# Kernel tuning notes

Hardware: AMD Instinct MI355X
Metric: run time of the kernel (lower is better)

Reference implementation:

```python
"""Hybrid bidirectional encoder trunk (2 layers) applied to two request groups that share the same weights.

Inputs:  x_prompt (BATCH, SEQ, D_MODEL), x_sample (DEC_BATCH, DEC_SEQ, D_MODEL),
         mem_prompt (BATCH, MEM_LEN, D_MODEL), mem_sample (DEC_BATCH, MEM_LEN, D_MODEL), weights.
Outputs: y_prompt (BATCH, SEQ, D_MODEL), y_sample (DEC_BATCH, DEC_SEQ, D_MODEL).
Per layer:
  x += W_out [ NA2D heads | short gated conv channels | windowed GQA+sink heads ] (W_in rmsnorm(x))
  x += CrossAttn(rmsnorm(x), rmsnorm(mem))
  x += PEER(rmsnorm(x))
then one final rmsnorm.
"""
import jax
import jax.numpy as jnp
from jax import lax
import numpy as np

D_MODEL = 1024
BATCH = 2
SEQ = 8192
DEPTH = 2
DEC_BATCH = 8
DEC_SEQ = 8192

GRID_W = 64
HEAD_DIM = 64
NA_HEADS = 6
NA_WIN_H = 8
NA_WIN_W = 16
NA_DIM = NA_HEADS * HEAD_DIM
SC_DIM = 256
SC_WIDTH = 3
SWA_HEADS = 6
SWA_KV_HEADS = 2
SWA_GROUP = SWA_HEADS // SWA_KV_HEADS
SWA_WINDOW = 128
SWA_BLOCK = 128
SWA_DIM = SWA_HEADS * HEAD_DIM
SWA_KV_DIM = SWA_KV_HEADS * HEAD_DIM
T5_BUCKETS = 32
T5_MAX_DIST = 128
MIX_DIM = NA_DIM + SC_DIM + SWA_DIM
IN_SPLITS = (NA_DIM, NA_DIM, NA_DIM, SC_DIM, SC_DIM, SC_DIM, SWA_DIM, SWA_KV_DIM, SWA_KV_DIM)
IN_DIM = 3 * NA_DIM + 3 * SC_DIM + SWA_DIM + 2 * SWA_KV_DIM
MEM_LEN = 256
XA_HEADS = 4
XA_HEAD_DIM = 128
XA_DIM = XA_HEADS * XA_HEAD_DIM
PEER_HEADS = 8
PEER_NKEYS = 128
PEER_EXPERTS = PEER_NKEYS * PEER_NKEYS
PEER_TOPK = 16
PEER_KEY_DIM = 256
PEER_HALF = PEER_KEY_DIM // 2
PEER_CHUNK = 128
RMS_EPS = 1e-6
NEG_INF = -1e30


def rmsnorm(x, g):
    xf = x.astype(jnp.float32)
    y = xf * lax.rsqrt(jnp.mean(xf * xf, axis=-1, keepdims=True) + RMS_EPS)
    return (y * g.astype(jnp.float32)).astype(x.dtype)


def t5_bucket(rel):
    nb = T5_BUCKETS // 2
    max_exact = nb // 2
    ret = (rel > 0).astype(np.int32) * nb
    n = np.abs(rel)
    large = max_exact + (np.log(np.maximum(n, 1) / max_exact) / np.log(T5_MAX_DIST / max_exact) * (nb - max_exact)).astype(np.int32)
    large = np.minimum(large, nb - 1)
    return (ret + np.where(n < max_exact, n, large)).astype(np.int32)


def neighborhood_attention(q, k, v, rpb):
    b, s = q.shape[0], q.shape[1]
    rows = s // GRID_W
    kh = min(NA_WIN_H, rows)
    grid = lambda t: t.reshape(b, rows, GRID_W, NA_HEADS, HEAD_DIM)
    qg, kg, vg = grid(q), grid(k), grid(v)
    col = np.arange(GRID_W)
    col_start = np.clip(col - NA_WIN_W // 2, 0, GRID_W - NA_WIN_W)
    col_idx = col_start[:, None] + np.arange(NA_WIN_W)[None, :]
    dc_idx = col_idx - col[:, None] + (NA_WIN_W - 1)
    scale = HEAD_DIM ** -0.5

    def row_block(r):
        r0 = jnp.clip(r - kh // 2, 0, rows - kh)
        rows_idx = r0 + jnp.arange(kh)
        k_r = jnp.take(kg, rows_idx, axis=1)[:, :, col_idx]
        v_r = jnp.take(vg, rows_idx, axis=1)[:, :, col_idx]
        q_r = lax.dynamic_index_in_dim(qg, r, axis=1, keepdims=False)
        logits = jnp.einsum("bchd,bicjhd->bhcij", q_r, k_r).astype(jnp.float32) * scale
        dr_idx = rows_idx - r + (NA_WIN_H - 1)
        bias = rpb[dr_idx[None, :, None], dc_idx[:, None, :]]
        logits = logits + jnp.transpose(bias, (3, 0, 1, 2)).astype(jnp.float32)
        p = jax.nn.softmax(logits.reshape(b, NA_HEADS, GRID_W, kh * NA_WIN_W), axis=-1).reshape(logits.shape)
        return jnp.einsum("bhcij,bicjhd->bchd", p.astype(v.dtype), v_r)

    out = lax.map(row_block, jnp.arange(rows))
    return jnp.transpose(out, (1, 0, 2, 3, 4)).reshape(b, s, NA_DIM)


def short_conv_mixer(gate_b, gate_c, hx, w):
    u = gate_c * hx
    half = SC_WIDTH // 2
    s = u.shape[1]
    up = jnp.pad(u, ((0, 0), (half, half), (0, 0)))
    y = up[:, 0:s] * w[0]
    for tap in range(1, SC_WIDTH):
        y = y + up[:, tap:tap + s] * w[tap]
    return gate_b * y


def window_gqa(q, k, v, bias_off, sink):
    b, s = q.shape[0], q.shape[1]
    blk = SWA_BLOCK
    nb = s // blk
    qb = q.reshape(b, nb, blk, SWA_KV_HEADS, SWA_GROUP, HEAD_DIM)
    pad = ((0, 0), (blk, blk), (0, 0), (0, 0))
    kp = jnp.pad(k, pad).reshape(b, nb + 2, blk, SWA_KV_HEADS, HEAD_DIM)
    vp = jnp.pad(v, pad).reshape(b, nb + 2, blk, SWA_KV_HEADS, HEAD_DIM)
    kband = jnp.concatenate([kp[:, :-2], kp[:, 1:-1], kp[:, 2:]], axis=2)
    vband = jnp.concatenate([vp[:, :-2], vp[:, 1:-1], vp[:, 2:]], axis=2)
    logits = jnp.einsum("bnqhgd,bnjhd->bnhgqj", qb, kband).astype(jnp.float32) * (HEAD_DIM ** -0.5)
    a = np.arange(blk)[:, None]
    j = np.arange(3 * blk)[None, :]
    off = j - blk - a
    in_win = np.abs(off) <= SWA_WINDOW
    key_pos = (np.arange(nb)[:, None] - 1) * blk + np.arange(3 * blk)[None, :]
    valid = (key_pos >= 0) & (key_pos < s)
    mask = in_win[None, :, :] & valid[:, None, :]
    bias = bias_off[np.clip(off + SWA_WINDOW, 0, 2 * SWA_WINDOW)]
    bias = jnp.transpose(bias.reshape(blk, 3 * blk, SWA_KV_HEADS, SWA_GROUP), (2, 3, 0, 1)).astype(jnp.float32)
    logits = jnp.where(mask[None, :, None, None], logits + bias[None, None], NEG_INF)
    sk = sink.astype(jnp.float32).reshape(1, 1, SWA_KV_HEADS, SWA_GROUP, 1, 1)
    m = jnp.maximum(jnp.max(logits, axis=-1, keepdims=True), sk)
    p = jnp.exp(logits - m)
    p = p / (jnp.sum(p, axis=-1, keepdims=True) + jnp.exp(sk - m))
    out = jnp.einsum("bnhgqj,bnjhd->bnqhgd", p.astype(v.dtype), vband)
    return out.reshape(b, s, SWA_DIM)


def mem_cross_attention(xn, memn, wq, wk, wv, wo):
    b, s = xn.shape[0], xn.shape[1]
    m = memn.shape[1]
    q = (xn @ wq).reshape(b, s, XA_HEADS, XA_HEAD_DIM)
    k = (memn @ wk).reshape(b, m, XA_HEADS, XA_HEAD_DIM)
    v = (memn @ wv).reshape(b, m, XA_HEADS, XA_HEAD_DIM)
    logits = jnp.einsum("bshd,bmhd->bhsm", q, k).astype(jnp.float32) * (XA_HEAD_DIM ** -0.5)
    p = jax.nn.softmax(logits, axis=-1)
    o = jnp.einsum("bhsm,bmhd->bshd", p.astype(v.dtype), v).reshape(b, s, XA_DIM)
    return o @ wo


def peer_ffn(xn, wq, subkeys, u, v):
    b, s, d = xn.shape
    xt = xn.reshape(-1, PEER_CHUNK, d)

    def chunk(xc):
        q = (xc @ wq).reshape(PEER_CHUNK, PEER_HEADS, 2, PEER_HALF)
        scores = jnp.einsum("thpe,hpne->thpn", q, subkeys)
        top_s, top_i = lax.top_k(scores, PEER_TOPK)
        cand = top_s[:, :, 0, :, None] + top_s[:, :, 1, None, :]
        cand_idx = top_i[:, :, 0, :, None] * PEER_NKEYS + top_i[:, :, 1, None, :]
        cand = cand.reshape(PEER_CHUNK, PEER_HEADS, PEER_TOPK * PEER_TOPK)
        cand_idx = cand_idx.reshape(PEER_CHUNK, PEER_HEADS, PEER_TOPK * PEER_TOPK)
        best_s, best_pos = lax.top_k(cand, PEER_TOPK)
        expert = jnp.take_along_axis(cand_idx, best_pos, axis=-1)
        gate = jax.nn.softmax(best_s.astype(jnp.float32), axis=-1)
        act = jax.nn.gelu(jnp.einsum("thkd,td->thk", u[expert], xc).astype(jnp.float32), approximate=False)
        w = (gate * act).astype(xc.dtype)
        return jnp.einsum("thk,thkd->td", w, v[expert])

    return lax.map(chunk, xt).reshape(b, s, d)


def encoder_trunk(x, mem, norm_mix_g, w_in, na_rpb, conv_w, swa_sink, t5_bias, w_out,
                  norm_xa_g, norm_mem_g, w_xq, w_xk, w_xv, w_xo,
                  norm_ffn_g, peer_wq, peer_subkeys, peer_u, peer_v, final_g):
    b, s = x.shape[0], x.shape[1]
    offsets = np.arange(-SWA_WINDOW, SWA_WINDOW + 1)
    bias_off = t5_bias[t5_bucket(offsets)]
    split_at = [int(i) for i in np.cumsum(IN_SPLITS)[:-1]]
    for l in range(DEPTH):
        h = rmsnorm(x, norm_mix_g[l])
        z = h @ w_in[l]
        na_q, na_k, na_v, sc_b, sc_c, sc_h, sw_q, sw_k, sw_v = jnp.split(z, split_at, axis=-1)
        y_na = neighborhood_attention(na_q.reshape(b, s, NA_HEADS, HEAD_DIM),
                                      na_k.reshape(b, s, NA_HEADS, HEAD_DIM),
                                      na_v.reshape(b, s, NA_HEADS, HEAD_DIM), na_rpb[l])
        y_sc = short_conv_mixer(sc_b, sc_c, sc_h, conv_w[l])
        y_sw = window_gqa(sw_q.reshape(b, s, SWA_HEADS, HEAD_DIM),
                          sw_k.reshape(b, s, SWA_KV_HEADS, HEAD_DIM),
                          sw_v.reshape(b, s, SWA_KV_HEADS, HEAD_DIM), bias_off, swa_sink[l])
        x = x + jnp.concatenate([y_na, y_sc, y_sw], axis=-1) @ w_out[l]
        x = x + mem_cross_attention(rmsnorm(x, norm_xa_g[l]), rmsnorm(mem, norm_mem_g[l]),
                                    w_xq[l], w_xk[l], w_xv[l], w_xo[l])
        x = x + peer_ffn(rmsnorm(x, norm_ffn_g[l]), peer_wq[l], peer_subkeys[l], peer_u[l], peer_v[l])
    return rmsnorm(x, final_g)


def setup_inputs(seed: int = 0) -> dict:
    key = jax.random.key(seed)
    ks = jax.random.split(key, 24)
    f32 = jnp.float32
    nrm = lambda k, shape, scale: jax.random.normal(k, shape, f32) * scale
    gain = lambda k, shape: 1.0 + 0.02 * jax.random.normal(k, shape, f32)
    return {
        "x_prompt": nrm(ks[0], (BATCH, SEQ, D_MODEL), 1.0),
        "x_sample": nrm(ks[1], (DEC_BATCH, DEC_SEQ, D_MODEL), 1.0),
        "mem_prompt": nrm(ks[2], (BATCH, MEM_LEN, D_MODEL), 1.0),
        "mem_sample": nrm(ks[3], (DEC_BATCH, MEM_LEN, D_MODEL), 1.0),
        "norm_mix_g": gain(ks[4], (DEPTH, D_MODEL)),
        "w_in": nrm(ks[5], (DEPTH, D_MODEL, IN_DIM), D_MODEL ** -0.5),
        "na_rpb": nrm(ks[6], (DEPTH, 2 * NA_WIN_H - 1, 2 * NA_WIN_W - 1, NA_HEADS), 0.1),
        "conv_w": nrm(ks[7], (DEPTH, SC_WIDTH, SC_DIM), SC_WIDTH ** -0.5),
        "swa_sink": nrm(ks[8], (DEPTH, SWA_HEADS), 0.5),
        "t5_bias": nrm(ks[9], (T5_BUCKETS, SWA_HEADS), 0.1),
        "w_out": nrm(ks[10], (DEPTH, MIX_DIM, D_MODEL), MIX_DIM ** -0.5),
        "norm_xa_g": gain(ks[11], (DEPTH, D_MODEL)),
        "norm_mem_g": gain(ks[12], (DEPTH, D_MODEL)),
        "w_xq": nrm(ks[13], (DEPTH, D_MODEL, XA_DIM), D_MODEL ** -0.5),
        "w_xk": nrm(ks[14], (DEPTH, D_MODEL, XA_DIM), D_MODEL ** -0.5),
        "w_xv": nrm(ks[15], (DEPTH, D_MODEL, XA_DIM), D_MODEL ** -0.5),
        "w_xo": nrm(ks[16], (DEPTH, XA_DIM, D_MODEL), XA_DIM ** -0.5),
        "norm_ffn_g": gain(ks[17], (DEPTH, D_MODEL)),
        "peer_wq": nrm(ks[18], (DEPTH, D_MODEL, PEER_HEADS * PEER_KEY_DIM), D_MODEL ** -0.5),
        "peer_subkeys": nrm(ks[19], (DEPTH, PEER_HEADS, 2, PEER_NKEYS, PEER_HALF), PEER_HALF ** -0.5),
        "peer_u": nrm(ks[20], (DEPTH, PEER_EXPERTS, D_MODEL), D_MODEL ** -0.5),
        "peer_v": nrm(ks[21], (DEPTH, PEER_EXPERTS, D_MODEL), D_MODEL ** -0.5),
        "final_g": gain(ks[22], (D_MODEL,)),
    }


def reference(x_prompt, x_sample, mem_prompt, mem_sample, norm_mix_g, w_in, na_rpb, conv_w,
              swa_sink, t5_bias, w_out, norm_xa_g, norm_mem_g, w_xq, w_xk, w_xv, w_xo,
              norm_ffn_g, peer_wq, peer_subkeys, peer_u, peer_v, final_g):
    y_prompt = encoder_trunk(x_prompt, mem_prompt, norm_mix_g, w_in, na_rpb, conv_w, swa_sink, t5_bias, w_out,
                             norm_xa_g, norm_mem_g, w_xq, w_xk, w_xv, w_xo,
                             norm_ffn_g, peer_wq, peer_subkeys, peer_u, peer_v, final_g)
    y_sample = encoder_trunk(x_sample, mem_sample, norm_mix_g, w_in, na_rpb, conv_w, swa_sink, t5_bias, w_out,
                             norm_xa_g, norm_mem_g, w_xq, w_xk, w_xv, w_xo,
                             norm_ffn_g, peer_wq, peer_subkeys, peer_u, peer_v, final_g)
    return (y_prompt, y_sample)
```

## Files before the change

### kernel.hip

```cpp
#include <hip/hip_runtime.h>
#include <hip/hip_cooperative_groups.h>
#include <cstdio>
#include <cstdint>
namespace cg = cooperative_groups;

#ifndef ONE_LAUNCH
#define ONE_LAUNCH 1
#endif

#define DI __device__ __forceinline__
typedef unsigned short bf16_t;
typedef short bf16x8 __attribute__((ext_vector_type(8)));
typedef short s16x4 __attribute__((ext_vector_type(4)));
typedef float f32x16 __attribute__((ext_vector_type(16)));
typedef float f32x4 __attribute__((ext_vector_type(4)));
typedef float f32x2 __attribute__((ext_vector_type(2)));
typedef unsigned u32x4 __attribute__((ext_vector_type(4)));
typedef unsigned u32x2 __attribute__((ext_vector_type(2)));
typedef __bf16 bf2_t __attribute__((ext_vector_type(2)));

constexpr int T = 81920, DM = 1024, SEQ = 8192;
constexpr int IN_DIM = 2560;
constexpr float LOG2E = 1.4426950408889634f;
constexpr float RMS_EPS = 1e-6f;
constexpr int NPHASE = 17;

constexpr int Z_NAQ = 0, Z_NAK = 384, Z_NAV = 768, Z_SCB = 1152, Z_SCC = 1408, Z_SCH = 1664, Z_SWQ = 1920, Z_SWK = 2304, Z_SWV = 2432;

__device__ const unsigned char T5TAB[257] = {
15,15,15,15,15,15,15,15,15,15,15,15,15,15,15,15,15,15,15,15,15,15,15,15,15,15,15,15,15,15,15,15,15,15,15,15,15,15,14,14,14,14,14,14,14,14,14,14,14,14,14,14,14,14,14,14,14,14,14,14,14,14,14,14,14,13,13,13,13,13,13,13,13,13,13,13,13,13,13,13,13,13,13,12,12,12,12,12,12,12,12,12,12,12,12,12,12,11,11,11,11,11,11,11,11,11,10,10,10,10,10,10,10,9,9,9,9,8,8,8,8,7,6,5,4,3,2,1,0,17,18,19,20,21,22,23,24,24,24,24,25,25,25,25,26,26,26,26,26,26,26,27,27,27,27,27,27,27,27,27,28,28,28,28,28,28,28,28,28,28,28,28,28,28,29,29,29,29,29,29,29,29,29,29,29,29,29,29,29,29,29,29,30,30,30,30,30,30,30,30,30,30,30,30,30,30,30,30,30,30,30,30,30,30,30,30,30,30,30,31,31,31,31,31,31,31,31,31,31,31,31,31,31,31,31,31,31,31,31,31,31,31,31,31,31,31,31,31,31,31,31,31,31,31,31,31,31};
__device__ const unsigned char PAIRTAB[64] = {
0x00,0x01,0x02,0x03,0x04,0x05,0x06,0x07,0x08,0x09,0x0a,0x0b,0x0c,0x0d,0x0e,0x0f,
0x10,0x11,0x12,0x13,0x14,0x15,0x16,0x17,
0x20,0x21,0x22,0x23,0x24,
0x30,0x31,0x32,0x33,
0x40,0x41,0x42,
0x50,0x51,0x60,0x61,0x70,0x71,
0x80,0x90,0xa0,0xb0,0xc0,0xd0,0xe0,0xf0,
0,0,0,0,0,0,0,0,0,0,0,0,0,0};

struct Params {
  const float* x_prompt; const float* x_sample; const float* mem_prompt; const float* mem_sample;
  const float* norm_mix_g; const float* w_in; const float* na_rpb; const float* conv_w; const float* swa_sink; const float* t5_bias;
  const float* w_out; const float* norm_xa_g; const float* norm_mem_g; const float* w_xq; const float* w_xk; const float* w_xv; const float* w_xo;
  const float* norm_ffn_g; const float* peer_wq; const float* peer_subkeys; const float* peer_u; const float* peer_v; const float* final_g;
  float* x;
  unsigned char* ws;
};
constexpr size_t OFF_Z = 0;
constexpr size_t OFF_Q = 0;
constexpr size_t OFF_O = (size_t)T * 512 * 2;
constexpr size_t OFF_TOPS = (size_t)T * 1024 * 2;
constexpr size_t OFF_YMIX = OFF_Z + (size_t)T * IN_DIM * 2;
constexpr size_t OFF_WIN = OFF_YMIX + (size_t)T * DM * 2;
constexpr size_t OFF_WOUT = OFF_WIN + (size_t)2 * 2560 * 1024 * 2;
constexpr size_t OFF_WXQ = OFF_WOUT + (size_t)2 * 1024 * 1024 * 2;
constexpr size_t OFF_WXKV = OFF_WXQ + (size_t)2 * 512 * 1024 * 2;
constexpr size_t OFF_WXO = OFF_WXKV + (size_t)2 * 1024 * 1024 * 2;
constexpr size_t OFF_WPQ = OFF_WXO + (size_t)2 * 1024 * 512 * 2;
constexpr size_t OFF_SUBK = OFF_WPQ + (size_t)2 * 2048 * 1024 * 2;
constexpr size_t OFF_PU = OFF_SUBK + (size_t)2 * 8 * 2 * 128 * 128 * 2;
constexpr size_t OFF_PV = OFF_PU + (size_t)2 * 16384 * 1024 * 2;
constexpr size_t OFF_MEMKV = OFF_PV + (size_t)2 * 16384 * 1024 * 2;
constexpr size_t WS_NEED = OFF_MEMKV + (size_t)2 * 2560 * 1024 * 2;

DI unsigned pk2(float a, float b) { f32x2 v = {a, b}; return __builtin_bit_cast(unsigned, __builtin_convertvector(v, bf2_t)); }
DI bf16_t bf1(float a) { return (bf16_t)(pk2(a, 0.f) & 0xffffu); }
DI float bf_lo(unsigned u) { return __uint_as_float(u << 16); }
DI float bf_hi(unsigned u) { return __uint_as_float(u & 0xffff0000u); }
#define MFMA32(a, b, c) __builtin_amdgcn_mfma_f32_32x32x16_bf16((a), (b), (c), 0, 0, 0)
DI int crow(int i, int h) { return (i & 3) + 8 * (i >> 2) + 4 * h; }
DI int tid() { int t = threadIdx.x; asm volatile("" : "+v"(t)); return t; }
template <int CTRL> DI float dpp(float v) { return __int_as_float(__builtin_amdgcn_update_dpp(0, __float_as_int(v), CTRL, 0xf, 0xf, true)); }
DI float xor16(float v) { return __int_as_float(__builtin_amdgcn_ds_swizzle(__float_as_int(v), 0x401F)); }
DI float xor32(float v, int lane) { return __int_as_float(__builtin_amdgcn_ds_bpermute((lane ^ 32) << 2, __float_as_int(v))); }
DI float row_sum(float v) { v += dpp<0xB1>(v); v += dpp<0x4E>(v); v += dpp<0x141>(v); v += dpp<0x140>(v); return v; }
DI float wave_sum(float v, int lane) { v = row_sum(v); v += xor16(v); v += xor32(v, lane); return v; }
DI float rdlane_f(float v, int l) { return __int_as_float(__builtin_amdgcn_readlane(__float_as_int(v), l)); }

constexpr int LDT = 72;
constexpr int GEMM_BUF = 128 * LDT;
constexpr int SMEM_RSTD = 4 * GEMM_BUF * 2;
constexpr int SMEM_BYTES = SMEM_RSTD + 512;

template <bool AF32>
DI void gemm_tile(const void* __restrict__ Ap, int lda, const bf16_t* __restrict__ Bp, int K, unsigned char* smem, f32x16 (&acc)[2][2]) {
  bf16_t* As = (bf16_t*)smem; bf16_t* Bs = As + 2 * GEMM_BUF; float* rs = (float*)(smem + SMEM_RSTD);
  const int t = tid(), lane = t & 63, wid = t >> 6, wm = wid >> 1, wn = wid & 1, r = lane & 31, h = lane >> 5;
#pragma unroll
  for (int a = 0; a < 2; ++a)
#pragma unroll
    for (int b = 0; b < 2; ++b)
#pragma unroll
      for (int i = 0; i < 16; ++i) acc[a][b][i] = 0.f;
  f32x4 af[8]; u32x4 ab[4]; u32x4 bb[4]; float ss[8];
#pragma unroll
  for (int i = 0; i < 8; ++i) ss[i] = 0.f;
  const int nk = K >> 6;
  const unsigned voA = AF32 ? (unsigned)(((t >> 4) * lda + (t & 15) * 4) * 4) : (unsigned)(((t >> 3) * lda + (t & 7) * 8) * 2);
  const unsigned voB = (unsigned)(((t >> 3) * K + (t & 7) * 8) * 2);
  const char* Ac = (const char*)Ap; const char* Bc = (const char*)Bp;
#define GEMM_LDG(kt) { \
    if constexpr (AF32) { _Pragma("unroll") for (int i = 0; i < 8; ++i) af[i] = *(const f32x4*)(Ac + ((size_t)(16 * i) * lda + (kt) * 64) * 4 + voA); } \
    else { _Pragma("unroll") for (int i = 0; i < 4; ++i) ab[i] = *(const u32x4*)(Ac + ((size_t)(32 * i) * lda + (kt) * 64) * 2 + voA); } \
    _Pragma("unroll") for (int i = 0; i < 4; ++i) bb[i] = *(const u32x4*)(Bc + ((size_t)(32 * i) * K + (kt) * 64) * 2 + voB); }
#define GEMM_STS(buf) { \
    bf16_t* a_ = As + (buf) * GEMM_BUF; bf16_t* b_ = Bs + (buf) * GEMM_BUF; \
    if constexpr (AF32) { _Pragma("unroll") for (int i = 0; i < 8; ++i) { f32x4 v = af[i]; ss[i] += v.x * v.x + v.y * v.y + v.z * v.z + v.w * v.w; \
        u32x2 pk = {pk2(v.x, v.y), pk2(v.z, v.w)}; *(u32x2*)(a_ + ((t >> 4) + 16 * i) * LDT + (t & 15) * 4) = pk; } } \
    else { _Pragma("unroll") for (int i = 0; i < 4; ++i) *(u32x4*)(a_ + ((t >> 3) + 32 * i) * LDT + (t & 7) * 8) = ab[i]; } \
    _Pragma("unroll") for (int i = 0; i < 4; ++i) *(u32x4*)(b_ + ((t >> 3) + 32 * i) * LDT + (t & 7) * 8) = bb[i]; }
  GEMM_LDG(0);
  GEMM_STS(0);
  __syncthreads();
#pragma unroll 1
  for (int kt = 0; kt < nk; ++kt) {
    const int cur = kt & 1;
    if (kt + 1 < nk) GEMM_LDG(kt + 1);
    {
      const bf16_t* a = As + cur * GEMM_BUF + (64 * wm + r) * LDT + 8 * h;
      const bf16_t* b = Bs + cur * GEMM_BUF + (64 * wn + r) * LDT + 8 * h;
#pragma unroll
      for (int ks = 0; ks < 4; ++ks) {
        const bf16x8 a0 = *(const bf16x8*)(a + 16 * ks), a1 = *(const bf16x8*)(a + 32 * LDT + 16 * ks);
        const bf16x8 b0 = *(const bf16x8*)(b + 16 * ks), b1 = *(const bf16x8*)(b + 32 * LDT + 16 * ks);
        acc[0][0] = MFMA32(a0, b0, acc[0][0]); acc[0][1] = MFMA32(a0, b1, acc[0][1]);
        acc[1][0] = MFMA32(a1, b0, acc[1][0]); acc[1][1] = MFMA32(a1, b1, acc[1][1]);
      }
    }
    if (kt + 1 < nk) GEMM_STS(cur ^ 1);
    __syncthreads();
  }
#undef GEMM_LDG
#undef GEMM_STS
  if constexpr (AF32) {
#pragma unroll
    for (int i = 0; i < 8; ++i) {
      float s = ss[i];
      s = row_sum(s);
      if ((t & 15) == 0) rs[(t >> 4) + 16 * i] = rsqrtf(s * (1.0f / 1024.0f) + RMS_EPS);
    }
    __syncthreads();
  }
}

template <int LDC>
DI void epi_bf16_scaled(const f32x16 (&acc)[2][2], unsigned char* smem, bf16_t* C) {
  const float* rs = (const float*)(smem + SMEM_RSTD);
  const int t = tid(), lane = t & 63, wid = t >> 6, wm = wid >> 1, wn = wid & 1, r = lane & 31, h = lane >> 5;
  bf16_t* ct = (bf16_t*)smem + (64 * wm + 4 * h) * 136 + 64 * wn + r;
  const float* rsw = rs + 64 * wm + 4 * h;
#pragma unroll
  for (int mi = 0; mi < 2; ++mi)
#pragma unroll
    for (int i = 0; i < 16; ++i) {
      const int rowc = 32 * mi + (i & 3) + 8 * (i >> 2);
      const float sc = rsw[rowc];
#pragma unroll
      for (int ni = 0; ni < 2; ++ni) ct[rowc * 136 + 32 * ni] = bf1(acc[mi][ni][i] * sc);
    }
  __syncthreads();
  const bf16_t* cs = (const bf16_t*)smem + (t >> 4) * 136 + 8 * (t & 15);
  char* cg_ = (char*)C; const unsigned vo = (unsigned)(((t >> 4) * LDC + 8 * (t & 15)) * 2);
#pragma unroll
  for (int j = 0; j < 8; ++j) *(u32x4*)(cg_ + (size_t)(16 * j) * LDC * 2 + vo) = *(const u32x4*)(cs + 16 * j * 136);
  __syncthreads();
}
DI void epi_resid(const f32x16 (&acc)[2][2], unsigned char* smem, float* X) {
  const int t = tid(), lane = t & 63, wid = t >> 6, wm = wid >> 1, wn = wid & 1, r = lane & 31, h = lane >> 5;
  float* ct = (float*)smem + (64 * wm + 4 * h) * 132 + 64 * wn + r;
#pragma unroll
  for (int mi = 0; mi < 2; ++mi)
#pragma unroll
    for (int i = 0; i < 16; ++i) {
      const int rowc = 32 * mi + (i & 3) + 8 * (i >> 2);
#pragma unroll
      for (int ni = 0; ni < 2; ++ni) ct[rowc * 132 + 32 * ni] = acc[mi][ni][i];
    }
  __syncthreads();
  const float* cs = (const float*)smem + (t >> 5) * 132 + 4 * (t & 31);
  char* xg = (char*)X; const unsigned vo = (unsigned)(((t >> 5) * DM + 4 * (t & 31)) * 4);
#pragma unroll
  for (int j = 0; j < 16; ++j) {
    f32x4* px = (f32x4*)(xg + (size_t)(8 * j) * DM * 4 + vo);
    const f32x4 a = *(const f32x4*)(cs + 8 * j * 132);
    *px = *px + a;
  }
  __syncthreads();
}

template <int D, class F>
DI void attn_tile(const bf16_t* Ks, const bf16_t* Vt, const bf16x8 (&qf)[D / 16], f32x16 (&o)[D / 32], float& m, float& l, F fn, int r, int h, int lane) {
  f32x16 s;
#pragma unroll
  for (int i = 0; i < 16; ++i) s[i] = 0.f;
#pragma unroll
  for (int ks = 0; ks < D / 16; ++ks) { const bf16x8 a = *(const bf16x8*)(Ks + r * (D + 8) + 16 * ks + 8 * h); s = MFMA32(a, qf[ks], s); }
  float mx = -INFINITY;
#pragma unroll
  for (int i = 0; i < 16; ++i) { s[i] = fn(s[i], i); mx = fmaxf(mx, s[i]); }
  mx = fmaxf(mx, xor32(mx, lane));
  const float mn = fmaxf(m, mx);
  const float alpha = __builtin_amdgcn_exp2f(m - mn);
  m = mn;
  float sum = 0.f;
#pragma unroll
  for (int i = 0; i < 16; ++i) { s[i] = __builtin_amdgcn_exp2f(s[i] - mn); sum += s[i]; }
  l = l * alpha + sum;
#pragma unroll
  for (int dt = 0; dt < D / 32; ++dt)
#pragma unroll
    for (int i = 0; i < 16; ++i) o[dt][i] *= alpha;
  bf16x8 pf[2];
#pragma unroll
  for (int s2 = 0; s2 < 2; ++s2) {
    u32x4 pk = {pk2(s[8 * s2], s[8 * s2 + 1]), pk2(s[8 * s2 + 2], s[8 * s2 + 3]), pk2(s[8 * s2 + 4], s[8 * s2 + 5]), pk2(s[8 * s2 + 6], s[8 * s2 + 7])};
    pf[s2] = __builtin_bit_cast(bf16x8, pk);
  }
#pragma unroll
  for (int dt = 0; dt < D / 32; ++dt)
#pragma unroll
    for (int s2 = 0; s2 < 2; ++s2) {
      const bf16_t* vp = Vt + (32 * dt + r) * 40 + 16 * s2 + 4 * h;
      const s16x4 lo = *(const s16x4*)vp, hi = *(const s16x4*)(vp + 8);
      const bf16x8 a = __builtin_shufflevector(lo, hi, 0, 1, 2, 3, 4, 5, 6, 7);
      o[dt] = MFMA32(a, pf[s2], o[dt]);
    }
}
DI void vt_store(bf16_t* Vt, u32x4 v, int c8, int kk) {
#pragma unroll
  for (int e = 0; e < 8; ++e) Vt[(8 * c8 + e) * 40 + kk] = (bf16_t)((v[e >> 1] >> (16 * (e & 1))) & 0xffffu);
}
template <int ND>
DI void attn_out(const f32x16 (&o)[ND], float l, bf16_t* yp, int h, int lane) {
  const float lt = l + xor32(l, lane);
  const float inv = 1.0f / lt;
#pragma unroll
  for (int dt = 0; dt < ND; ++dt)
#pragma unroll
    for (int g = 0; g < 4; ++g) {
      u32x2 v = {pk2(o[dt][4 * g] * inv, o[dt][4 * g + 1] * inv), pk2(o[dt][4 * g + 2] * inv, o[dt][4 * g + 3] * inv)};
      *(u32x2*)(yp + 32 * dt + 8 * g + 4 * h) = v;
    }
}

constexpr int AT64_BUF = 32 * 72 + 64 * 40;
DI void swa_item(const Params& p, int l, int item, unsigned char* smem) {
  const int t = tid(), lane = t & 63, w = t >> 6, r = lane & 31, h = lane >> 5;
  const int head = item % 6, n = (item / 6) & 63, b = item / 384, hkv = head / 3;
  bf16_t* st = (bf16_t*)smem;
  float* bt = (float*)(smem + 2 * AT64_BUF * 2);
  __syncthreads();
  for (int i = t; i < 257; i += 256) bt[i] = p.t5_bias[T5TAB[i] * 6 + head] * LOG2E;
  const size_t tok0 = (size_t)b * SEQ;
  const int q0 = n * 128 + 32 * w;
  bf16x8 qf[4];
  { const bf16_t* qp = ((bf16_t*)(p.ws + OFF_Z)) + (tok0 + q0 + r) * IN_DIM + Z_SWQ + head * 64 + 8 * h;
#pragma unroll
    for (int ks = 0; ks < 4; ++ks) qf[ks] = *(const bf16x8*)(qp + 16 * ks); }
  f32x16 o[2];
#pragma unroll
  for (int dt = 0; dt < 2; ++dt)
#pragma unroll
    for (int i = 0; i < 16; ++i) o[dt][i] = 0.f;
  float m = p.swa_sink[l * 6 + head] * LOG2E, lsum = (h == 0) ? 1.f : 0.f;
  const int kt_lo = (n == 0) ? 4 : 0, kt_hi = (n == 63) ? 8 : 12;
  const int kk = t >> 3, c8 = t & 7;
  const bf16_t* kbase = ((bf16_t*)(p.ws + OFF_Z)) + (tok0 + (size_t)(n * 128 + kk)) * IN_DIM + Z_SWK + hkv * 64 + 8 * c8;
  u32x4 kr, vr;
  { const bf16_t* kp = kbase + (ptrdiff_t)(32 * kt_lo - 128) * IN_DIM; kr = *(const u32x4*)kp; vr = *(const u32x4*)(kp + 128); }
  *(u32x4*)(st + kk * 72 + 8 * c8) = kr; vt_store(st + 32 * 72, vr, c8, kk);
  __syncthreads();
  const float sc2 = 0.125f * LOG2E;
  for (int kt = kt_lo; kt < kt_hi; ++kt) {
    const int cur = (kt - kt_lo) & 1;
    if (kt + 1 < kt_hi) { const bf16_t* kp = kbase + (ptrdiff_t)(32 * (kt + 1) - 128) * IN_DIM; kr = *(const u32x4*)kp; vr = *(const u32x4*)(kp + 128); }
    if (kt >= w && kt <= w + 8) {
      const int kb = 32 * kt - 128 - 32 * w - r + 4 * h;
      attn_tile<64>(st + cur * AT64_BUF, st + cur * AT64_BUF + 32 * 72, qf, o, m, lsum,
        [&](float sv, int i) { const int oi = kb + (i & 3) + 8 * (i >> 2) + 128; const bool ok = (unsigned)oi <= 256u; const float bias = bt[ok ? oi : 0]; return ok ? sv * sc2 + bias : -INFINITY; }, r, h, lane);
    }
    if (kt + 1 < kt_hi) { bf16_t* sb = st + (cur ^ 1) * AT64_BUF; *(u32x4*)(sb + kk * 72 + 8 * c8) = kr; vt_store(sb + 32 * 72, vr, c8, kk); }
    __syncthreads();
  }
  attn_out<2>(o, lsum, ((bf16_t*)(p.ws + OFF_YMIX)) + (tok0 + q0 + r) * DM + 640 + head * 64, h, lane);
}

DI void na_item(const Params& p, int l, int item, unsigned char* smem) {
  const int t = tid(), lane = t & 63, w = t >> 6, r = lane & 31, h = lane >> 5;
  const int hp = item % 3, rr = (item / 3) & 127, b = item / 384;
  const int hh = w >> 1, qh = w & 1, head = 2 * hp + hh;
  bf16_t* st = (bf16_t*)smem;
  constexpr int NBUF = 2 * AT64_BUF;
  float* bt = (float*)(smem + 2 * NBUF * 2);
  __syncthreads();
  for (int i = t; i < 930; i += 256) { const int e = i % 465, hsel = i / 465; bt[i] = p.na_rpb[((size_t)l * 465 + e) * 6 + 2 * hp + hsel] * LOG2E; }
  const size_t tok0 = (size_t)b * SEQ;
  const int r0 = min(max(rr - 4, 0), 120);
  const int c = 32 * qh + r;
  bf16x8 qf[4];
  { const bf16_t* qp = ((bf16_t*)(p.ws + OFF_Z)) + (tok0 + rr * 64 + c) * IN_DIM + Z_NAQ + head * 64 + 8 * h;
#pragma unroll
    for (int ks = 0; ks < 4; ++ks) qf[ks] = *(const bf16x8*)(qp + 16 * ks); }
  f32x16 o[2];
#pragma unroll
  for (int dt = 0; dt < 2; ++dt)
#pragma unroll
    for (int i = 0; i < 16; ++i) o[dt][i] = 0.f;
  float m = -1e30f, lsum = 0.f;
  const int kk = t >> 3, c8 = t & 7;
  const bf16_t* kbase = ((bf16_t*)(p.ws + OFF_Z)) + (tok0 + (size_t)((r0 + (kk >> 4)) * 64 + (kk & 15))) * IN_DIM + Z_NAK + (2 * hp) * 64 + 8 * c8;
  u32x4 k0r, k1r, v0r, v1r;
#define NA_LDG(kt) { const bf16_t* kp = kbase + (size_t)(((kt) >> 2) * 128 + ((kt) & 3) * 16) * IN_DIM; \
    k0r = *(const u32x4*)kp; k1r = *(const u32x4*)(kp + 64); v0r = *(const u32x4*)(kp + 384); v1r = *(const u32x4*)(kp + 448); }
#define NA_STS(buf) { bf16_t* sb = st + (buf) * NBUF; *(u32x4*)(sb + kk * 72 + 8 * c8) = k0r; *(u32x4*)(sb + AT64_BUF + kk * 72 + 8 * c8) = k1r; \
    vt_store(sb + 32 * 72, v0r, c8, kk); vt_store(sb + AT64_BUF + 32 * 72, v1r, c8, kk); }
  NA_LDG(0);
  NA_STS(0);
  __syncthreads();
  const float sc2 = 0.125f * LOG2E;
  const int c0 = min(max(c - 8, 0), 48);
  const float* bth = bt + hh * 465;
  for (int kt = 0; kt < 16; ++kt) {
    const int cur = kt & 1;
    if (kt + 1 < 16) NA_LDG(kt + 1);
    const int rp = kt >> 2, cb = kt & 3;
    if (cb >= qh && cb <= qh + 2) {
      const bf16_t* sb = st + cur * NBUF + hh * AT64_BUF;
      const int drb = r0 + 2 * rp - rr + 7;
      const int kcb = 16 * cb;
      attn_tile<64>(sb, sb + 32 * 72, qf, o, m, lsum,
        [&](float sv, int i) { const int kq = (i & 3) + 8 * (i >> 2) + 4 * h; const int kcol = kcb + (kq & 15); const int dr = drb + (kq >> 4);
          const bool ok = (kcol >= c0) && (kcol < c0 + 16); const int bi = dr * 31 + (kcol - c + 15); const float bias = bth[ok ? bi : 0];
          return ok ? sv * sc2 + bias : -INFINITY; }, r, h, lane);
    }
    if (kt + 1 < 16) NA_STS(cur ^ 1);
    __syncthreads();
  }
#undef NA_LDG
#undef NA_STS
  attn_out<2>(o, lsum, ((bf16_t*)(p.ws + OFF_YMIX)) + (tok0 + rr * 64 + c) * DM + head * 64, h, lane);
}

DI void conv_item(const Params& p, int l, int item) {
  const int t = tid();
  const size_t tok = (size_t)item * 8 + (t >> 5);
  const int c8 = t & 31, pos = (int)(tok & (SEQ - 1));
  const bf16_t* zr = ((bf16_t*)(p.ws + OFF_Z)) + tok * IN_DIM + 8 * c8;
  const u32x4 bv = *(const u32x4*)(zr + Z_SCB);
  const u32x4 cc = *(const u32x4*)(zr + Z_SCC), hc = *(const u32x4*)(zr + Z_SCH);
  u32x4 cm = {0, 0, 0, 0}, hm = {0, 0, 0, 0}, cp = {0, 0, 0, 0}, hpv = {0, 0, 0, 0};
  if (pos > 0) { cm = *(const u32x4*)(zr - IN_DIM + Z_SCC); hm = *(const u32x4*)(zr - IN_DIM + Z_SCH); }
  if (pos < SEQ - 1) { cp = *(const u32x4*)(zr + IN_DIM + Z_SCC); hpv = *(const u32x4*)(zr + IN_DIM + Z_SCH); }
  const float* cw = p.conv_w + (size_t)l * 3 * 256 + 8 * c8;
  float y[8];
#pragma unroll
  for (int e = 0; e < 8; ++e) {
    const int wd = e >> 1;
    const float fb = (e & 1) ? bf_hi(bv[wd]) : bf_lo(bv[wd]);
    const float um = ((e & 1) ? bf_hi(cm[wd]) : bf_lo(cm[wd])) * ((e & 1) ? bf_hi(hm[wd]) : bf_lo(hm[wd]));
    const float uc = ((e & 1) ? bf_hi(cc[wd]) : bf_lo(cc[wd])) * ((e & 1) ? bf_hi(hc[wd]) : bf_lo(hc[wd]));
    const float up = ((e & 1) ? bf_hi(cp[wd]) : bf_lo(cp[wd])) * ((e & 1) ? bf_hi(hpv[wd]) : bf_lo(hpv[wd]));
    y[e] = fb * (um * cw[e] + uc * cw[256 + e] + up * cw[512 + e]);
  }
  u32x4 ov = {pk2(y[0], y[1]), pk2(y[2], y[3]), pk2(y[4], y[5]), pk2(y[6], y[7])};
  *(u32x4*)(((bf16_t*)(p.ws + OFF_YMIX)) + tok * DM + 384 + 8 * c8) = ov;
}

constexpr int AT128_BUF = 32 * 136 + 128 * 40;
DI void xattn_item(const Params& p, int l, int item, unsigned char* smem) {
  const int t = tid(), lane = t & 63, w = t >> 6, r = lane & 31, h = lane >> 5;
  const int qt = item & 63, head = (item >> 6) & 3, b = item >> 8;
  bf16_t* st = (bf16_t*)smem;
  const size_t tok = (size_t)b * SEQ + qt * 128 + 32 * w + r;
  bf16x8 qf[8];
  { const bf16_t* qp = ((bf16_t*)(p.ws + OFF_Q)) + tok * 512 + head * 128 + 8 * h;
#pragma unroll
    for (int ks = 0; ks < 8; ++ks) qf[ks] = *(const bf16x8*)(qp + 16 * ks); }
  f32x16 o[4];
#pragma unroll
  for (int dt = 0; dt < 4; ++dt)
#pragma unroll
    for (int i = 0; i < 16; ++i) o[dt][i] = 0.f;
  float m = -1e30f, lsum = 0.f;
  const int kk = t >> 4, c8 = t & 15;
  const bf16_t* kbase = ((bf16_t*)(p.ws + OFF_MEMKV)) + ((size_t)l * 2560 + (size_t)b * 256 + kk) * 1024 + head * 128 + 8 * c8;
  u32x4 k0r, k1r, v0r, v1r;
#define XA_LDG(kt) { const bf16_t* kp = kbase + (size_t)(32 * (kt)) * 1024; \
    k0r = *(const u32x4*)kp; k1r = *(const u32x4*)(kp + 16 * 1024); v0r = *(const u32x4*)(kp + 512); v1r = *(const u32x4*)(kp + 16 * 1024 + 512); }
#define XA_STS(buf) { bf16_t* sb = st + (buf) * AT128_BUF; *(u32x4*)(sb + kk * 136 + 8 * c8) = k0r; *(u32x4*)(sb + (kk + 16) * 136 + 8 * c8) = k1r; \
    vt_store(sb + 32 * 136, v0r, c8, kk); vt_store(sb + 32 * 136, v1r, c8, kk + 16); }
  __syncthreads();
  XA_LDG(0);
  XA_STS(0);
  __syncthreads();
  const float sc2 = 0.08838834764831845f * LOG2E;
  for (int kt = 0; kt < 8; ++kt) {
    const int cur = kt & 1;
    if (kt + 1 < 8) XA_LDG(kt + 1);
    { const bf16_t* sb = st + cur * AT128_BUF;
      attn_tile<128>(sb, sb + 32 * 136, qf, o, m, lsum, [&](float sv, int) { return sv * sc2; }, r, h, lane); }
    if (kt + 1 < 8) XA_STS(cur ^ 1);
    __syncthreads();
  }
#undef XA_LDG
#undef XA_STS
  attn_out<4>(o, lsum, ((bf16_t*)(p.ws + OFF_O)) + tok * 512 + head * 128, h, lane);
}

DI void transpose_job(const float* __restrict__ src, int K, int N, const float* __restrict__ g, bf16_t* __restrict__ dst, unsigned char* smem) {
  float* tl = (float*)smem;
  const int tn = N / 64, ntile = (K / 64) * tn, t = threadIdx.x;
  for (int tile = blockIdx.x; tile < ntile; tile += gridDim.x) {
    const int k0 = (tile / tn) * 64, n0 = (tile % tn) * 64;
    __syncthreads();
#pragma unroll 4
    for (int i = 0; i < 16; ++i) { const int kk = (t >> 6) + 4 * i; float v = src[(size_t)(k0 + kk) * N + n0 + (t & 63)]; if (g) v *= g[k0 + kk]; tl[kk * 65 + (t & 63)] = v; }
    __syncthreads();
#pragma unroll 4
    for (int i = 0; i < 16; ++i) { const int nn = (t >> 6) + 4 * i; dst[(size_t)(n0 + nn) * K + k0 + (t & 63)] = bf1(tl[(t & 63) * 65 + nn]); }
  }
}
DI void convert_job(const float* __restrict__ src, bf16_t* __restrict__ dst, size_t n4) {
  for (size_t i = (size_t)blockIdx.x * 256 + threadIdx.x; i < n4; i += (size_t)gridDim.x * 256) {
    const f32x4 v = ((const f32x4*)src)[i];
    u32x2 o = {pk2(v.x, v.y), pk2(v.z, v.w)};
    ((u32x2*)dst)[i] = o;
  }
}

constexpr float F8_SCALE = 64.0f, F8_INV = 1.0f / 64.0f;
DI unsigned pk4_fp8(f32x4 v) {
  int w = 0;
  w = __builtin_amdgcn_cvt_pk_fp8_f32(v.x * F8_SCALE, v.y * F8_SCALE, w, false);
  w = __builtin_amdgcn_cvt_pk_fp8_f32(v.z * F8_SCALE, v.w * F8_SCALE, w, true);
  return (unsigned)w;
}
DI void convert_fp8_job(const float* __restrict__ src, unsigned char* __restrict__ dst, size_t n16) {
  for (size_t i = (size_t)blockIdx.x * 256 + threadIdx.x; i < n16; i += (size_t)gridDim.x * 256) {
    const f32x4* s = (const f32x4*)src + 4 * i;
    u32x4 o = {pk4_fp8(s[0]), pk4_fp8(s[1]), pk4_fp8(s[2]), pk4_fp8(s[3])};
    ((u32x4*)dst)[i] = o;
  }
}

DI void phase_prologue(const Params& p, unsigned char* smem) {
  { const size_t n4p = (size_t)16384 * 256, n4 = (size_t)T * 256;
    for (size_t i = (size_t)blockIdx.x * 256 + threadIdx.x; i < n4; i += (size_t)gridDim.x * 256)
      ((f32x4*)p.x)[i] = (i < n4p) ? ((const f32x4*)p.x_prompt)[i] : ((const f32x4*)p.x_sample)[i - n4p]; }
  for (int l = 0; l < 2; ++l) {
    transpose_job(p.w_in + (size_t)l * 1024 * 2560, 1024, 2560, p.norm_mix_g + l * 1024, ((bf16_t*)(p.ws + OFF_WIN)) + (size_t)l * 2560 * 1024, smem);
    transpose_job(p.w_out + (size_t)l * 1024 * 1024, 1024, 1024, nullptr, ((bf16_t*)(p.ws + OFF_WOUT)) + (size_t)l * 1024 * 1024, smem);
    transpose_job(p.w_xq + (size_t)l * 1024 * 512, 1024, 512, p.norm_xa_g + l * 1024, ((bf16_t*)(p.ws + OFF_WXQ)) + (size_t)l * 512 * 1024, smem);
    transpose_job(p.w_xk + (size_t)l * 1024 * 512, 1024, 512, p.norm_mem_g + l * 1024, ((bf16_t*)(p.ws + OFF_WXKV)) + (size_t)l * 1024 * 1024, smem);
    transpose_job(p.w_xv + (size_t)l * 1024 * 512, 1024, 512, p.norm_mem_g + l * 1024, ((bf16_t*)(p.ws + OFF_WXKV)) + (size_t)l * 1024 * 1024 + (size_t)512 * 1024, smem);
    transpose_job(p.w_xo + (size_t)l * 512 * 1024, 512, 1024, nullptr, ((bf16_t*)(p.ws + OFF_WXO)) + (size_t)l * 1024 * 512, smem);
    transpose_job(p.peer_wq + (size_t)l * 1024 * 2048, 1024, 2048, p.norm_ffn_g + l * 1024, ((bf16_t*)(p.ws + OFF_WPQ)) + (size_t)l * 2048 * 1024, smem);
  }
  convert_job(p.peer_subkeys, ((bf16_t*)(p.ws + OFF_SUBK)), (size_t)2 * 8 * 2 * 128 * 128 / 4);
  convert_fp8_job(p.peer_u, (unsigned char*)(p.ws + OFF_PU), (size_t)2 * 16384 * 1024 / 16);
  convert_fp8_job(p.peer_v, (unsigned char*)(p.ws + OFF_PV), (size_t)2 * 16384 * 1024 / 16);
}

#define TILE_WALK(NT, MT8) const int nx_ = gridDim.x >> 3, xcd_ = blockIdx.x & 7; \
  for (int j_ = blockIdx.x >> 3; j_ < (MT8) * (NT); j_ += nx_) { const int mt = (j_ / (NT)) * 8 + xcd_, nt = j_ % (NT);

DI void phase_in_gemm(const Params& p, int l, unsigned char* smem) {
  f32x16 acc[2][2];
  { TILE_WALK(20, 80)
    gemm_tile<true>(p.x + (size_t)mt * 128 * DM, DM, ((bf16_t*)(p.ws + OFF_WIN)) + ((size_t)l * 2560 + nt * 128) * 1024, 1024, smem, acc);
    epi_bf16_scaled<IN_DIM>(acc, smem, ((bf16_t*)(p.ws + OFF_Z)) + (size_t)mt * 128 * IN_DIM + nt * 128);
  } }
  if (l == 0) {
    for (int j = blockIdx.x; j < 20 * 8 * 2; j += gridDim.x) {
      const int ll = j / 160, mt = (j % 160) >> 3, nt = j & 7, b = mt >> 1;
      const float* A = (b < 2 ? p.mem_prompt + (size_t)b * 256 * DM : p.mem_sample + (size_t)(b - 2) * 256 * DM) + (size_t)(mt & 1) * 128 * DM;
      gemm_tile<true>(A, DM, ((bf16_t*)(p.ws + OFF_WXKV)) + ((size_t)ll * 1024 + nt * 128) * 1024, 1024, smem, acc);
      epi_bf16_scaled<1024>(acc, smem, ((bf16_t*)(p.ws + OFF_MEMKV)) + ((size_t)ll * 2560 + mt * 128) * 1024 + nt * 128);
    }
  }
}
DI void phase_out_gemm(const Params& p, int l, unsigned char* smem) {
  f32x16 acc[2][2];
  TILE_WALK(8, 80)
    gemm_tile<false>(((bf16_t*)(p.ws + OFF_YMIX)) + (size_t)mt * 128 * DM, DM, ((bf16_t*)(p.ws + OFF_WOUT)) + ((size_t)l * 1024 + nt * 128) * 1024, 1024, smem, acc);
    epi_resid(acc, smem, p.x + (size_t)mt * 128 * DM + nt * 128);
  }
}
DI void phase_xq_gemm(const Params& p, int l, unsigned char* smem) {
  f32x16 acc[2][2];
  TILE_WALK(4, 80)
    gemm_tile<true>(p.x + (size_t)mt * 128 * DM, DM, ((bf16_t*)(p.ws + OFF_WXQ)) + ((size_t)l * 512 + nt * 128) * 1024, 1024, smem, acc);
    epi_bf16_scaled<512>(acc, smem, ((bf16_t*)(p.ws + OFF_Q)) + (size_t)mt * 128 * 512 + nt * 128);
  }
}
DI void phase_xo_gemm(const Params& p, int l, unsigned char* smem) {
  f32x16 acc[2][2];
  TILE_WALK(8, 80)
    gemm_tile<false>(((bf16_t*)(p.ws + OFF_O)) + (size_t)mt * 128 * 512, 512, ((bf16_t*)(p.ws + OFF_WXO)) + ((size_t)l * 1024 + nt * 128) * 512, 512, smem, acc);
    epi_resid(acc, smem, p.x + (size_t)mt * 128 * DM + nt * 128);
  }
}
DI void phase_peer_q(const Params& p, int l, unsigned char* smem) {
  f32x16 acc[2][2];
  const int t = tid(), lane = t & 63, wid = t >> 6, wm = wid >> 1, wn = wid & 1, r = lane & 31, h = lane >> 5;
  const float* rs = (const float*)(smem + SMEM_RSTD);
  bf16_t* Qs = (bf16_t*)smem; bf16_t* SKs = Qs + 128 * 136;
  TILE_WALK(16, 80)
    gemm_tile<true>(p.x + (size_t)mt * 128 * DM, DM, ((bf16_t*)(p.ws + OFF_WPQ)) + ((size_t)l * 2048 + nt * 128) * 1024, 1024, smem, acc);
#pragma unroll
    for (int mi = 0; mi < 2; ++mi)
#pragma unroll
      for (int i = 0; i < 16; ++i) {
        const int row = 64 * wm + 32 * mi + crow(i, h);
        const float sc = rs[row];
#pragma unroll
        for (int ni = 0; ni < 2; ++ni) Qs[row * 136 + 64 * wn + 32 * ni + r] = bf1(acc[mi][ni][i] * sc);
      }
    { const bf16_t* sk = ((bf16_t*)(p.ws + OFF_SUBK)) + ((size_t)(l * 16 + nt) * 128) * 128;
#pragma unroll
      for (int i = 0; i < 8; ++i) { const int row = (t >> 4) + 16 * i, c8 = t & 15; *(u32x4*)(SKs + row * 136 + 8 * c8) = *(const u32x4*)(sk + row * 128 + 8 * c8); } }
    __syncthreads();
    f32x16 sc[4];
#pragma unroll
    for (int n4 = 0; n4 < 4; ++n4)
#pragma unroll
      for (int i = 0; i < 16; ++i) sc[n4][i] = 0.f;
#pragma unroll 2
    for (int ks = 0; ks < 8; ++ks) {
      const bf16x8 bq = *(const bf16x8*)(Qs + (32 * wid + r) * 136 + 16 * ks + 8 * h);
#pragma unroll
      for (int n4 = 0; n4 < 4; ++n4) { const bf16x8 a = *(const bf16x8*)(SKs + (32 * n4 + r) * 136 + 16 * ks + 8 * h); sc[n4] = MFMA32(a, bq, sc[n4]); }
    }
    __syncthreads();
#pragma unroll
    for (int n4 = 0; n4 < 4; ++n4)
#pragma unroll
      for (int i = 0; i < 16; ++i) sc[n4][i] = __uint_as_float((__float_as_uint(sc[n4][i]) & ~127u) | (unsigned)(32 * n4 + crow(i, h)));
    float res[16];
#pragma unroll
    for (int rd = 0; rd < 16; ++rd) {
      float mx = -INFINITY;
#pragma unroll
      for (int n4 = 0; n4 < 4; ++n4)
#pragma unroll
        for (int i = 0; i < 16; ++i) mx = fmaxf(mx, sc[n4][i]);
      const float M = fmaxf(mx, xor32(mx, lane));
      res[rd] = M;
#pragma unroll
      for (int n4 = 0; n4 < 4; ++n4)
#pragma unroll
        for (int i = 0; i < 16; ++i) sc[n4][i] = (sc[n4][i] == M) ? -INFINITY : sc[n4][i];
    }
    if (h == 0) {
      float* dst = ((float*)(p.ws + OFF_TOPS)) + (((size_t)mt * 128 + 32 * wid + r) * 16 + nt) * 16;
#pragma unroll
      for (int g = 0; g < 4; ++g) { f32x4 v = {res[4 * g], res[4 * g + 1], res[4 * g + 2], res[4 * g + 3]}; *(f32x4*)(dst + 4 * g) = v; }
    }
  }
}

DI void fp8x16_dot(const u32x4 u, const float (&xn)[16], float& d) {
#pragma unroll
  for (int dw = 0; dw < 4; ++dw) {
    const f32x2 lo = __builtin_amdgcn_cvt_pk_f32_fp8((int)u[dw], false), hi = __builtin_amdgcn_cvt_pk_f32_fp8((int)u[dw], true);
    d += lo.x * xn[4 * dw] + lo.y * xn[4 * dw + 1]; d += hi.x * xn[4 * dw + 2] + hi.y * xn[4 * dw + 3];
  }
}
DI void fp8x16_axpy(const u32x4 u, float w, float (&out)[16]) {
#pragma unroll
  for (int dw = 0; dw < 4; ++dw) {
    const f32x2 lo = __builtin_amdgcn_cvt_pk_f32_fp8((int)u[dw], false), hi = __builtin_amdgcn_cvt_pk_f32_fp8((int)u[dw], true);
    out[4 * dw] += w * lo.x; out[4 * dw + 1] += w * lo.y; out[4 * dw + 2] += w * hi.x; out[4 * dw + 3] += w * hi.y;
  }
}
DI void phase_peer_experts(const Params& p, int l, bool last) {
  const int t = tid(), lane = t & 63, wid = t >> 6;
  const unsigned char* pu = (const unsigned char*)(p.ws + OFF_PU) + (size_t)l * 16384 * 1024 + 16 * lane;
  const unsigned char* pv = (const unsigned char*)(p.ws + OFF_PV) + (size_t)l * 16384 * 1024 + 16 * lane;
  const float* gf = p.norm_ffn_g + l * 1024 + 16 * lane;
  const int pr = PAIRTAB[lane], ci = pr >> 4, cj = pr & 15;
  for (int tok = blockIdx.x * 4 + wid; tok < T; tok += gridDim.x * 4) {
    float* xr = p.x + (size_t)tok * DM + 16 * lane;
    float xn[16], out[16];
    {
      f32x4 xa[4];
#pragma unroll
      for (int k = 0; k < 4; ++k) xa[k] = *(const f32x4*)(xr + 4 * k);
      float ss = 0.f;
#pragma unroll
      for (int k = 0; k < 4; ++k) ss += xa[k].x * xa[k].x + xa[k].y * xa[k].y + xa[k].z * xa[k].z + xa[k].w * xa[k].w;
      ss = wave_sum(ss, lane);
      const float rstd = rsqrtf(ss * (1.0f / 1024.0f) + RMS_EPS);
#pragma unroll
      for (int k = 0; k < 4; ++k) { const f32x4 g = *(const f32x4*)(gf + 4 * k);
        xn[4 * k] = xa[k].x * rstd * g.x; xn[4 * k + 1] = xa[k].y * rstd * g.y; xn[4 * k + 2] = xa[k].z * rstd * g.z; xn[4 * k + 3] = xa[k].w * rstd * g.w; }
    }
#pragma unroll
    for (int k = 0; k < 16; ++k) out[k] = 0.f;
    const float* ts = ((float*)(p.ws + OFF_TOPS)) + (size_t)tok * 256;
    for (int hd = 0; hd < 8; ++hd) {
      const float sa = ts[hd * 32 + ci], sb = ts[hd * 32 + 16 + cj];
      const float val = (lane < 50) ? sa + sb : -INFINITY;
      const int idx = (int)((__float_as_uint(sa) & 127u) * 128u + (__float_as_uint(sb) & 127u));
      int rank = 0;
#pragma unroll
      for (int c = 0; c < 50; ++c) { const float vc = rdlane_f(val, c); rank += ((vc > val) || (vc == val && c < lane)) ? 1 : 0; }
      const bool selected = (rank < 16) && (lane < 50);
      unsigned long long sel = __ballot(selected);
      const float vmax = rdlane_f(val, 0);
      const float e = selected ? __expf(val - vmax) : 0.f;
      const float esum = wave_sum(e, lane);
      const float gate = e / esum;
      int ce = 0; float cgt = 0.f;
#pragma unroll
      for (int rd = 0; rd < 16; ++rd) {
        const int s = __ffsll((long long)sel) - 1; sel &= sel - 1;
        const int ex = __builtin_amdgcn_readlane(idx, s); const float gg = rdlane_f(gate, s);
        ce = (lane == rd) ? ex : ce; cgt = (lane == rd) ? gg : cgt;
      }
      float myd = 0.f;
      {
        u32x4 u[16];
#pragma unroll
        for (int k = 0; k < 16; ++k) { const int ex = __builtin_amdgcn_readlane(ce, k); u[k] = *(const u32x4*)(pu + (size_t)ex * 1024); }
#pragma unroll
        for (int k = 0; k < 16; ++k) {
          float d = 0.f;
          fp8x16_dot(u[k], xn, d);
          d = wave_sum(d, lane);
          myd = (lane == k) ? d : myd;
        }
      }
      myd *= F8_INV;
      const float wgt = cgt * (0.5f * myd * (1.0f + erff(myd * 0.70710678118654752f))) * F8_INV;
      {
        u32x4 u[16];
#pragma unroll
        for (int k = 0; k < 16; ++k) { const int ex = __builtin_amdgcn_readlane(ce, k); u[k] = *(const u32x4*)(pv + (size_t)ex * 1024); }
#pragma unroll
        for (int k = 0; k < 16; ++k) fp8x16_axpy(u[k], rdlane_f(wgt, k), out);
      }
    }
    f32x4 xo[4];
#pragma unroll
    for (int k = 0; k < 4; ++k) { const f32x4 xa = *(const f32x4*)(xr + 4 * k); xo[k].x = xa.x + out[4 * k]; xo[k].y = xa.y + out[4 * k + 1]; xo[k].z = xa.z + out[4 * k + 2]; xo[k].w = xa.w + out[4 * k + 3]; }
    if (last) {
      float s2 = 0.f;
#pragma unroll
      for (int k = 0; k < 4; ++k) s2 += xo[k].x * xo[k].x + xo[k].y * xo[k].y + xo[k].z * xo[k].z + xo[k].w * xo[k].w;
      s2 = wave_sum(s2, lane);
      const float r2 = rsqrtf(s2 * (1.0f / 1024.0f) + RMS_EPS);
      const float* fg = p.final_g + 16 * lane;
#pragma unroll
      for (int k = 0; k < 4; ++k) xo[k] = xo[k] * r2 * *(const f32x4*)(fg + 4 * k);
    }
#pragma unroll
    for (int k = 0; k < 4; ++k) *(f32x4*)(xr + 4 * k) = xo[k];
  }
}

DI void run_phase(const Params& p, int ph, unsigned char* smem) {
  if (ph == 0) { phase_prologue(p, smem); return; }
  const int l = (ph - 1) >> 3, s = (ph - 1) & 7;
  switch (s) {
    case 0: phase_in_gemm(p, l, smem); break;
    case 1:
      for (int it = blockIdx.x; it < 3840; it += gridDim.x) na_item(p, l, it, smem);
      for (int it = blockIdx.x; it < 3840; it += gridDim.x) swa_item(p, l, it, smem);
      for (int it = blockIdx.x; it < 10240; it += gridDim.x) conv_item(p, l, it);
      break;
    case 2: phase_out_gemm(p, l, smem); break;
    case 3: phase_xq_gemm(p, l, smem); break;
    case 4: for (int it = blockIdx.x; it < 2560; it += gridDim.x) xattn_item(p, l, it, smem); break;
    case 5: phase_xo_gemm(p, l, smem); break;
    case 6: phase_peer_q(p, l, smem); break;
    case 7: phase_peer_experts(p, l, l == 1); break;
  }
}
#if ONE_LAUNCH
template <int L>
DI void run_layer(const Params& p, unsigned char* smem, cg::grid_group& grid) {
  phase_in_gemm(p, L, smem); grid.sync();
  for (int it = blockIdx.x; it < 3840; it += gridDim.x) na_item(p, L, it, smem);
  for (int it = blockIdx.x; it < 3840; it += gridDim.x) swa_item(p, L, it, smem);
  for (int it = blockIdx.x; it < 10240; it += gridDim.x) conv_item(p, L, it);
  grid.sync();
  phase_out_gemm(p, L, smem); grid.sync();
  phase_xq_gemm(p, L, smem); grid.sync();
  for (int it = blockIdx.x; it < 2560; it += gridDim.x) xattn_item(p, L, it, smem);
  grid.sync();
  phase_xo_gemm(p, L, smem); grid.sync();
  phase_peer_q(p, L, smem); grid.sync();
  phase_peer_experts(p, L, L == 1);
}
__global__ void __launch_bounds__(256, 2) fwd(Params p) {
  __shared__ __attribute__((aligned(16))) unsigned char smem[SMEM_BYTES];
  cg::grid_group grid = cg::this_grid();
  phase_prologue(p, smem); grid.sync();
  run_layer<0>(p, smem, grid); grid.sync();
  run_layer<1>(p, smem, grid);
}
#else
#define DK(name, body) __global__ void __launch_bounds__(256, 2) name(Params p, int l) { __shared__ __attribute__((aligned(16))) unsigned char smem[SMEM_BYTES]; body; }
DK(k_prologue, phase_prologue(p, smem))
DK(k_in_gemm, phase_in_gemm(p, l, smem))
DK(k_na, for (int it = blockIdx.x; it < 3840; it += gridDim.x) na_item(p, l, it, smem))
DK(k_swa, for (int it = blockIdx.x; it < 3840; it += gridDim.x) swa_item(p, l, it, smem))
DK(k_conv, for (int it = blockIdx.x; it < 10240; it += gridDim.x) conv_item(p, l, it))
DK(k_out_gemm, phase_out_gemm(p, l, smem))
DK(k_xq_gemm, phase_xq_gemm(p, l, smem))
DK(k_xattn, for (int it = blockIdx.x; it < 2560; it += gridDim.x) xattn_item(p, l, it, smem))
DK(k_xo_gemm, phase_xo_gemm(p, l, smem))
DK(k_peer_q, phase_peer_q(p, l, smem))
DK(k_peer_e, phase_peer_experts(p, l, l == 1))
#endif

extern "C" void kernel_launch(void* const* d_in, const int* in_sizes, int n_in, void* d_out, int out_size, void* d_ws, size_t ws_size, hipStream_t stream) {
  static int grid_blocks = 0;
  if (!grid_blocks) {
    int dev = 0, cus = 0, per_cu = 2;
    (void)hipGetDevice(&dev);
    (void)hipDeviceGetAttribute(&cus, hipDeviceAttributeMultiprocessorCount, dev);
#if ONE_LAUNCH
    (void)hipOccupancyMaxActiveBlocksPerMultiprocessor(&per_cu, fwd, 256, 0);
#endif
    if (per_cu > 2) per_cu = 2;
    if (per_cu < 1) per_cu = 1;
    grid_blocks = cus * per_cu;
    grid_blocks -= grid_blocks % 8;
  }
  Params p{};
  const float* const* in = (const float* const*)d_in;
  p.x_prompt = in[0]; p.x_sample = in[1]; p.mem_prompt = in[2]; p.mem_sample = in[3];
  p.norm_mix_g = in[4]; p.w_in = in[5]; p.na_rpb = in[6]; p.conv_w = in[7]; p.swa_sink = in[8]; p.t5_bias = in[9];
  p.w_out = in[10]; p.norm_xa_g = in[11]; p.norm_mem_g = in[12]; p.w_xq = in[13]; p.w_xk = in[14]; p.w_xv = in[15]; p.w_xo = in[16];
  p.norm_ffn_g = in[17]; p.peer_wq = in[18]; p.peer_subkeys = in[19]; p.peer_u = in[20]; p.peer_v = in[21]; p.final_g = in[22];
  p.x = (float*)d_out;
  p.ws = (unsigned char*)d_ws;
  if (WS_NEED > ws_size) { fprintf(stderr, "workspace too small: need %zu have %zu\n", (size_t)WS_NEED, ws_size); return; }
#if ONE_LAUNCH
  void* args[] = {&p};
  hipError_t e = hipLaunchCooperativeKernel((void*)fwd, dim3(grid_blocks), dim3(256), args, 0, stream);
  if (e != hipSuccess) fprintf(stderr, "cooperative launch failed: %s (grid %d)\n", hipGetErrorString(e), grid_blocks);
#else
  const dim3 g(grid_blocks), b(256);
  k_prologue<<<g, b, 0, stream>>>(p, 0);
  for (int l = 0; l < 2; ++l) {
    k_in_gemm<<<g, b, 0, stream>>>(p, l);
    k_na<<<g, b, 0, stream>>>(p, l);
    k_swa<<<g, b, 0, stream>>>(p, l);
    k_conv<<<g, b, 0, stream>>>(p, l);
    k_out_gemm<<<g, b, 0, stream>>>(p, l);
    k_xq_gemm<<<g, b, 0, stream>>>(p, l);
    k_xattn<<<g, b, 0, stream>>>(p, l);
    k_xo_gemm<<<g, b, 0, stream>>>(p, l);
    k_peer_q<<<g, b, 0, stream>>>(p, l);
    k_peer_e<<<g, b, 0, stream>>>(p, l);
  }
#endif
}
```

Baseline: 12.36 ms.

## Use 512-thread blocks with 256x256 GEMM tiles and bf16 residual shadow

Blocks grow to 512 threads, one per CU. GEMM phases use 256x256 output tiles with 8 waves each doing 128x64, which raises operand reuse per LDS load. Non-GEMM phases split each block into two 256-thread virtual blocks, each with its own LDS half. A bf16 copy of the residual stream is kept, written in the residual epilogues and in the PEER output, so the input GEMM reads bf16 instead of converting fp32 activations on every tile. The SWA item's K loop is also restructured to a fixed trip count. The cost is an extra bf16 write of the residual per update, lower block-level occupancy, and larger per-wave accumulator register use.

```diff
diff --git a/kernel.hip b/kernel.hip
--- a/kernel.hip
+++ b/kernel.hip
@@ -4,6 +4,9 @@
 #include <cstdint>
 namespace cg = cooperative_groups;
 
+#ifndef PROBE
+#define PROBE 0
+#endif
 #ifndef ONE_LAUNCH
 #define ONE_LAUNCH 1
 #endif
@@ -62,7 +65,9 @@
 constexpr size_t OFF_PU = OFF_SUBK + (size_t)2 * 8 * 2 * 128 * 128 * 2;
 constexpr size_t OFF_PV = OFF_PU + (size_t)2 * 16384 * 1024 * 2;
 constexpr size_t OFF_MEMKV = OFF_PV + (size_t)2 * 16384 * 1024 * 2;
-constexpr size_t WS_NEED = OFF_MEMKV + (size_t)2 * 2560 * 1024 * 2;
+constexpr size_t OFF_XB = OFF_MEMKV + (size_t)2 * 2560 * 1024 * 2;
+constexpr size_t OFF_MEMB = OFF_XB + (size_t)T * DM * 2;
+constexpr size_t WS_NEED = OFF_MEMB + (size_t)2560 * 1024 * 2;
 
 DI unsigned pk2(float a, float b) { f32x2 v = {a, b}; return __builtin_bit_cast(unsigned, __builtin_convertvector(v, bf2_t)); }
 DI bf16_t bf1(float a) { return (bf16_t)(pk2(a, 0.f) & 0xffffu); }
@@ -70,7 +75,11 @@
 DI float bf_hi(unsigned u) { return __uint_as_float(u & 0xffff0000u); }
 #define MFMA32(a, b, c) __builtin_amdgcn_mfma_f32_32x32x16_bf16((a), (b), (c), 0, 0, 0)
 DI int crow(int i, int h) { return (i & 3) + 8 * (i >> 2) + 4 * h; }
-DI int tid() { int t = threadIdx.x; asm volatile("" : "+v"(t)); return t; }
+DI int tid() { int t = threadIdx.x & 255; asm volatile("" : "+v"(t)); return t; }
+DI int tid512() { int t = threadIdx.x; asm volatile("" : "+v"(t)); return t; }
+#define VHALF (__builtin_amdgcn_readfirstlane((int)(threadIdx.x >> 8)))
+#define VB ((int)(blockIdx.x * 2) + VHALF)
+#define NVB ((int)(gridDim.x * 2))
 template <int CTRL> DI float dpp(float v) { return __int_as_float(__builtin_amdgcn_update_dpp(0, __float_as_int(v), CTRL, 0xf, 0xf, true)); }
 DI float xor16(float v) { return __int_as_float(__builtin_amdgcn_ds_swizzle(__float_as_int(v), 0x401F)); }
 DI float xor32(float v, int lane) { return __int_as_float(__builtin_amdgcn_ds_bpermute((lane ^ 32) << 2, __float_as_int(v))); }
@@ -79,53 +88,53 @@
 DI float rdlane_f(float v, int l) { return __int_as_float(__builtin_amdgcn_readlane(__float_as_int(v), l)); }
 
 constexpr int LDT = 72;
-constexpr int GEMM_BUF = 128 * LDT;
-constexpr int SMEM_RSTD = 4 * GEMM_BUF * 2;
-constexpr int SMEM_BYTES = SMEM_RSTD + 512;
-
-template <bool AF32>
-DI void gemm_tile(const void* __restrict__ Ap, int lda, const bf16_t* __restrict__ Bp, int K, unsigned char* smem, f32x16 (&acc)[2][2]) {
-  bf16_t* As = (bf16_t*)smem; bf16_t* Bs = As + 2 * GEMM_BUF; float* rs = (float*)(smem + SMEM_RSTD);
-  const int t = tid(), lane = t & 63, wid = t >> 6, wm = wid >> 1, wn = wid & 1, r = lane & 31, h = lane >> 5;
-#pragma unroll
-  for (int a = 0; a < 2; ++a)
+constexpr int VSMEM = 74240;
+constexpr int GBUF = 512 * LDT * 2;
+constexpr int SMEM_RSTD = 2 * GBUF;
+constexpr int SMEM_BYTES = 2 * VSMEM;
+static_assert(SMEM_RSTD + 1024 <= SMEM_BYTES, "LDS map");
+
+template <bool SUMSQ>
+DI void gemm_tile(const bf16_t* __restrict__ Ap, int lda, const bf16_t* __restrict__ Bp, int K, unsigned char* smem, f32x16 (&acc)[4][2]) {
+  float* rs = (float*)(smem + SMEM_RSTD);
+  const int t = tid512(), lane = t & 63, wid = t >> 6, wm = wid >> 2, wn = wid & 3, r = lane & 31, h = lane >> 5;
+#pragma unroll
+  for (int a = 0; a < 4; ++a)
 #pragma unroll
     for (int b = 0; b < 2; ++b)
 #pragma unroll
       for (int i = 0; i < 16; ++i) acc[a][b][i] = 0.f;
-  f32x4 af[8]; u32x4 ab[4]; u32x4 bb[4]; float ss[8];
-#pragma unroll
-  for (int i = 0; i < 8; ++i) ss[i] = 0.f;
+  u32x4 ar[4], br[4]; float ss[4];
+#pragma unroll
+  for (int i = 0; i < 4; ++i) ss[i] = 0.f;
   const int nk = K >> 6;
-  const unsigned voA = AF32 ? (unsigned)(((t >> 4) * lda + (t & 15) * 4) * 4) : (unsigned)(((t >> 3) * lda + (t & 7) * 8) * 2);
-  const unsigned voB = (unsigned)(((t >> 3) * K + (t & 7) * 8) * 2);
+  const unsigned voA = (unsigned)(((t >> 3) * lda + (t & 7) * 8) * 2), voB = (unsigned)(((t >> 3) * K + (t & 7) * 8) * 2);
   const char* Ac = (const char*)Ap; const char* Bc = (const char*)Bp;
+  const int stoff = ((t >> 3) * LDT + (t & 7) * 8) * 2;
 #define GEMM_LDG(kt) { \
-    if constexpr (AF32) { _Pragma("unroll") for (int i = 0; i < 8; ++i) af[i] = *(const f32x4*)(Ac + ((size_t)(16 * i) * lda + (kt) * 64) * 4 + voA); } \
-    else { _Pragma("unroll") for (int i = 0; i < 4; ++i) ab[i] = *(const u32x4*)(Ac + ((size_t)(32 * i) * lda + (kt) * 64) * 2 + voA); } \
-    _Pragma("unroll") for (int i = 0; i < 4; ++i) bb[i] = *(const u32x4*)(Bc + ((size_t)(32 * i) * K + (kt) * 64) * 2 + voB); }
-#define GEMM_STS(buf) { \
-    bf16_t* a_ = As + (buf) * GEMM_BUF; bf16_t* b_ = Bs + (buf) * GEMM_BUF; \
-    if constexpr (AF32) { _Pragma("unroll") for (int i = 0; i < 8; ++i) { f32x4 v = af[i]; ss[i] += v.x * v.x + v.y * v.y + v.z * v.z + v.w * v.w; \
-        u32x2 pk = {pk2(v.x, v.y), pk2(v.z, v.w)}; *(u32x2*)(a_ + ((t >> 4) + 16 * i) * LDT + (t & 15) * 4) = pk; } } \
-    else { _Pragma("unroll") for (int i = 0; i < 4; ++i) *(u32x4*)(a_ + ((t >> 3) + 32 * i) * LDT + (t & 7) * 8) = ab[i]; } \
-    _Pragma("unroll") for (int i = 0; i < 4; ++i) *(u32x4*)(b_ + ((t >> 3) + 32 * i) * LDT + (t & 7) * 8) = bb[i]; }
+    _Pragma("unroll") for (int i = 0; i < 4; ++i) ar[i] = *(const u32x4*)(Ac + ((size_t)(64 * i) * lda + (kt) * 64) * 2 + voA); \
+    _Pragma("unroll") for (int i = 0; i < 4; ++i) br[i] = *(const u32x4*)(Bc + ((size_t)(64 * i) * K + (kt) * 64) * 2 + voB); }
+#define GEMM_STS(buf) { unsigned char* sa_ = smem + (buf) * GBUF + stoff; \
+    _Pragma("unroll") for (int i = 0; i < 4; ++i) { *(u32x4*)(sa_ + 64 * i * LDT * 2) = ar[i]; \
+      if constexpr (SUMSQ) { _Pragma("unroll") for (int e = 0; e < 4; ++e) { const float lo = bf_lo(ar[i][e]), hi = bf_hi(ar[i][e]); ss[i] += lo * lo + hi * hi; } } } \
+    _Pragma("unroll") for (int i = 0; i < 4; ++i) *(u32x4*)(sa_ + 256 * LDT * 2 + 64 * i * LDT * 2) = br[i]; }
   GEMM_LDG(0);
+  __syncthreads();
   GEMM_STS(0);
   __syncthreads();
 #pragma unroll 1
   for (int kt = 0; kt < nk; ++kt) {
     const int cur = kt & 1;
     if (kt + 1 < nk) GEMM_LDG(kt + 1);
-    {
-      const bf16_t* a = As + cur * GEMM_BUF + (64 * wm + r) * LDT + 8 * h;
-      const bf16_t* b = Bs + cur * GEMM_BUF + (64 * wn + r) * LDT + 8 * h;
-#pragma unroll
-      for (int ks = 0; ks < 4; ++ks) {
-        const bf16x8 a0 = *(const bf16x8*)(a + 16 * ks), a1 = *(const bf16x8*)(a + 32 * LDT + 16 * ks);
-        const bf16x8 b0 = *(const bf16x8*)(b + 16 * ks), b1 = *(const bf16x8*)(b + 32 * LDT + 16 * ks);
-        acc[0][0] = MFMA32(a0, b0, acc[0][0]); acc[0][1] = MFMA32(a0, b1, acc[0][1]);
-        acc[1][0] = MFMA32(a1, b0, acc[1][0]); acc[1][1] = MFMA32(a1, b1, acc[1][1]);
+    const bf16_t* a = (const bf16_t*)(smem + cur * GBUF) + (128 * wm + r) * LDT + 8 * h;
+    const bf16_t* b = (const bf16_t*)(smem + cur * GBUF) + 256 * LDT + (64 * wn + r) * LDT + 8 * h;
+#pragma unroll
+    for (int ks = 0; ks < 4; ++ks) {
+      const bf16x8 b0 = *(const bf16x8*)(b + 16 * ks), b1 = *(const bf16x8*)(b + 32 * LDT + 16 * ks);
+#pragma unroll
+      for (int mi = 0; mi < 4; ++mi) {
+        const bf16x8 av = *(const bf16x8*)(a + 32 * mi * LDT + 16 * ks);
+        acc[mi][0] = MFMA32(av, b0, acc[mi][0]); acc[mi][1] = MFMA32(av, b1, acc[mi][1]);
       }
     }
     if (kt + 1 < nk) GEMM_STS(cur ^ 1);
@@ -133,60 +142,67 @@
   }
 #undef GEMM_LDG
 #undef GEMM_STS
-  if constexpr (AF32) {
-#pragma unroll
-    for (int i = 0; i < 8; ++i) {
+  if constexpr (SUMSQ) {
+#pragma unroll
+    for (int i = 0; i < 4; ++i) {
       float s = ss[i];
-      s = row_sum(s);
-      if ((t & 15) == 0) rs[(t >> 4) + 16 * i] = rsqrtf(s * (1.0f / 1024.0f) + RMS_EPS);
+      s += dpp<0xB1>(s); s += dpp<0x4E>(s); s += dpp<0x141>(s);
+      if ((t & 7) == 0) rs[(t >> 3) + 64 * i] = rsqrtf(s * (1.0f / 1024.0f) + RMS_EPS);
     }
     __syncthreads();
   }
 }
 
 template <int LDC>
-DI void epi_bf16_scaled(const f32x16 (&acc)[2][2], unsigned char* smem, bf16_t* C) {
+DI void epi_bf16_scaled(const f32x16 (&acc)[4][2], unsigned char* smem, bf16_t* C) {
   const float* rs = (const float*)(smem + SMEM_RSTD);
-  const int t = tid(), lane = t & 63, wid = t >> 6, wm = wid >> 1, wn = wid & 1, r = lane & 31, h = lane >> 5;
-  bf16_t* ct = (bf16_t*)smem + (64 * wm + 4 * h) * 136 + 64 * wn + r;
-  const float* rsw = rs + 64 * wm + 4 * h;
-#pragma unroll
-  for (int mi = 0; mi < 2; ++mi)
+  const int t = tid512(), lane = t & 63, wid = t >> 6, wm = wid >> 2, wn = wid & 3, r = lane & 31, h = lane >> 5;
+  bf16_t* ct = (bf16_t*)smem + (128 * wm + 4 * h) * 264 + 64 * wn + r;
+  const float* rsw = rs + 128 * wm + 4 * h;
+#pragma unroll
+  for (int mi = 0; mi < 4; ++mi)
 #pragma unroll
     for (int i = 0; i < 16; ++i) {
       const int rowc = 32 * mi + (i & 3) + 8 * (i >> 2);
       const float sc = rsw[rowc];
 #pragma unroll
-      for (int ni = 0; ni < 2; ++ni) ct[rowc * 136 + 32 * ni] = bf1(acc[mi][ni][i] * sc);
-    }
-  __syncthreads();
-  const bf16_t* cs = (const bf16_t*)smem + (t >> 4) * 136 + 8 * (t & 15);
-  char* cg_ = (char*)C; const unsigned vo = (unsigned)(((t >> 4) * LDC + 8 * (t & 15)) * 2);
-#pragma unroll
-  for (int j = 0; j < 8; ++j) *(u32x4*)(cg_ + (size_t)(16 * j) * LDC * 2 + vo) = *(const u32x4*)(cs + 16 * j * 136);
-  __syncthreads();
-}
-DI void epi_resid(const f32x16 (&acc)[2][2], unsigned char* smem, float* X) {
-  const int t = tid(), lane = t & 63, wid = t >> 6, wm = wid >> 1, wn = wid & 1, r = lane & 31, h = lane >> 5;
-  float* ct = (float*)smem + (64 * wm + 4 * h) * 132 + 64 * wn + r;
-#pragma unroll
-  for (int mi = 0; mi < 2; ++mi)
-#pragma unroll
-    for (int i = 0; i < 16; ++i) {
-      const int rowc = 32 * mi + (i & 3) + 8 * (i >> 2);
-#pragma unroll
-      for (int ni = 0; ni < 2; ++ni) ct[rowc * 132 + 32 * ni] = acc[mi][ni][i];
-    }
-  __syncthreads();
+      for (int ni = 0; ni < 2; ++ni) ct[rowc * 264 + 32 * ni] = bf1(acc[mi][ni][i] * sc);
+    }
+  __syncthreads();
+  const bf16_t* cs = (const bf16_t*)smem + (t >> 5) * 264 + 8 * (t & 31);
+  char* cg_ = (char*)C; const unsigned vo = (unsigned)(((t >> 5) * LDC + 8 * (t & 31)) * 2);
+#pragma unroll
+  for (int j = 0; j < 16; ++j) *(u32x4*)(cg_ + (size_t)(16 * j) * LDC * 2 + vo) = *(const u32x4*)(cs + 16 * j * 264);
+}
+DI void epi_resid(const f32x16 (&acc)[4][2], unsigned char* smem, float* X, bf16_t* XB) {
+  const int t = tid512(), lane = t & 63, wid = t >> 6, wm = wid >> 2, wn = wid & 3, r = lane & 31, h = lane >> 5;
+  float* ct = (float*)smem + (128 * wm + 4 * h) * 132 + 64 * (wn & 1) + r;
   const float* cs = (const float*)smem + (t >> 5) * 132 + 4 * (t & 31);
-  char* xg = (char*)X; const unsigned vo = (unsigned)(((t >> 5) * DM + 4 * (t & 31)) * 4);
-#pragma unroll
-  for (int j = 0; j < 16; ++j) {
-    f32x4* px = (f32x4*)(xg + (size_t)(8 * j) * DM * 4 + vo);
-    const f32x4 a = *(const f32x4*)(cs + 8 * j * 132);
-    *px = *px + a;
-  }
-  __syncthreads();
+  const unsigned vo = (unsigned)((t >> 5) * DM + 4 * (t & 31));
+#pragma unroll 1
+  for (int hf = 0; hf < 2; ++hf) {
+    if (hf) __syncthreads();
+    if ((wn >> 1) == hf) {
+#pragma unroll
+      for (int mi = 0; mi < 4; ++mi)
+#pragma unroll
+        for (int i = 0; i < 16; ++i) {
+          const int rowc = 32 * mi + (i & 3) + 8 * (i >> 2);
+#pragma unroll
+          for (int ni = 0; ni < 2; ++ni) ct[rowc * 132 + 32 * ni] = acc[mi][ni][i];
+        }
+    }
+    __syncthreads();
+    char* xg = (char*)(X + 128 * hf); char* bg = (char*)(XB + 128 * hf);
+#pragma unroll
+    for (int j = 0; j < 16; ++j) {
+      f32x4* px = (f32x4*)(xg + ((size_t)(16 * j) * DM + vo) * 4);
+      const f32x4 v = *px + *(const f32x4*)(cs + 16 * j * 132);
+      *px = v;
+      u32x2 pk = {pk2(v.x, v.y), pk2(v.z, v.w)};
+      *(u32x2*)(bg + ((size_t)(16 * j) * DM + vo) * 2) = pk;
+    }
+  }
 }
 
 template <int D, class F>
@@ -267,20 +283,21 @@
   const int kt_lo = (n == 0) ? 4 : 0, kt_hi = (n == 63) ? 8 : 12;
   const int kk = t >> 3, c8 = t & 7;
   const bf16_t* kbase = ((bf16_t*)(p.ws + OFF_Z)) + (tok0 + (size_t)(n * 128 + kk)) * IN_DIM + Z_SWK + hkv * 64 + 8 * c8;
-  u32x4 kr, vr;
-  { const bf16_t* kp = kbase + (ptrdiff_t)(32 * kt_lo - 128) * IN_DIM; kr = *(const u32x4*)kp; vr = *(const u32x4*)(kp + 128); }
-  *(u32x4*)(st + kk * 72 + 8 * c8) = kr; vt_store(st + 32 * 72, vr, c8, kk);
+  u32x4 kr = {0, 0, 0, 0}, vr = {0, 0, 0, 0};
+  if (kt_lo == 0) { const bf16_t* kp = kbase + (ptrdiff_t)(-128) * IN_DIM; kr = *(const u32x4*)kp; vr = *(const u32x4*)(kp + 128);
+    *(u32x4*)(st + kk * 72 + 8 * c8) = kr; vt_store(st + 32 * 72, vr, c8, kk); }
   __syncthreads();
   const float sc2 = 0.125f * LOG2E;
-  for (int kt = kt_lo; kt < kt_hi; ++kt) {
-    const int cur = (kt - kt_lo) & 1;
-    if (kt + 1 < kt_hi) { const bf16_t* kp = kbase + (ptrdiff_t)(32 * (kt + 1) - 128) * IN_DIM; kr = *(const u32x4*)kp; vr = *(const u32x4*)(kp + 128); }
-    if (kt >= w && kt <= w + 8) {
+  for (int kt = 0; kt < 12; ++kt) {
+    const int cur = kt & 1;
+    const bool nxt = (kt + 1 >= kt_lo) && (kt + 1 < kt_hi);
+    if (nxt) { const bf16_t* kp = kbase + (ptrdiff_t)(32 * (kt + 1) - 128) * IN_DIM; kr = *(const u32x4*)kp; vr = *(const u32x4*)(kp + 128); }
+    if (kt >= kt_lo && kt < kt_hi && kt >= w && kt <= w + 8) {
       const int kb = 32 * kt - 128 - 32 * w - r + 4 * h;
       attn_tile<64>(st + cur * AT64_BUF, st + cur * AT64_BUF + 32 * 72, qf, o, m, lsum,
         [&](float sv, int i) { const int oi = kb + (i & 3) + 8 * (i >> 2) + 128; const bool ok = (unsigned)oi <= 256u; const float bias = bt[ok ? oi : 0]; return ok ? sv * sc2 + bias : -INFINITY; }, r, h, lane);
     }
-    if (kt + 1 < kt_hi) { bf16_t* sb = st + (cur ^ 1) * AT64_BUF; *(u32x4*)(sb + kk * 72 + 8 * c8) = kr; vt_store(sb + 32 * 72, vr, c8, kk); }
+    if (nxt) { bf16_t* sb = st + (cur ^ 1) * AT64_BUF; *(u32x4*)(sb + kk * 72 + 8 * c8) = kr; vt_store(sb + 32 * 72, vr, c8, kk); }
     __syncthreads();
   }
   attn_out<2>(o, lsum, ((bf16_t*)(p.ws + OFF_YMIX)) + (tok0 + q0 + r) * DM + 640 + head * 64, h, lane);
@@ -410,8 +427,8 @@
 
 DI void transpose_job(const float* __restrict__ src, int K, int N, const float* __restrict__ g, bf16_t* __restrict__ dst, unsigned char* smem) {
   float* tl = (float*)smem;
-  const int tn = N / 64, ntile = (K / 64) * tn, t = threadIdx.x;
-  for (int tile = blockIdx.x; tile < ntile; tile += gridDim.x) {
+  const int tn = N / 64, ntile = (K / 64) * tn, t = tid();
+  for (int tile = VB; tile < ntile; tile += NVB) {
     const int k0 = (tile / tn) * 64, n0 = (tile % tn) * 64;
     __syncthreads();
 #pragma unroll 4
@@ -422,7 +439,7 @@
   }
 }
 DI void convert_job(const float* __restrict__ src, bf16_t* __restrict__ dst, size_t n4) {
-  for (size_t i = (size_t)blockIdx.x * 256 + threadIdx.x; i < n4; i += (size_t)gridDim.x * 256) {
+  for (size_t i = (size_t)VB * 256 + tid(); i < n4; i += (size_t)NVB * 256) {
     const f32x4 v = ((const f32x4*)src)[i];
     u32x2 o = {pk2(v.x, v.y), pk2(v.z, v.w)};
     ((u32x2*)dst)[i] = o;
@@ -437,7 +454,7 @@
   return (unsigned)w;
 }
 DI void convert_fp8_job(const float* __restrict__ src, unsigned char* __restrict__ dst, size_t n16) {
-  for (size_t i = (size_t)blockIdx.x * 256 + threadIdx.x; i < n16; i += (size_t)gridDim.x * 256) {
+  for (size_t i = (size_t)VB * 256 + tid(); i < n16; i += (size_t)NVB * 256) {
     const f32x4* s = (const f32x4*)src + 4 * i;
     u32x4 o = {pk4_fp8(s[0]), pk4_fp8(s[1]), pk4_fp8(s[2]), pk4_fp8(s[3])};
     ((u32x4*)dst)[i] = o;
@@ -446,8 +463,11 @@
 
 DI void phase_prologue(const Params& p, unsigned char* smem) {
   { const size_t n4p = (size_t)16384 * 256, n4 = (size_t)T * 256;
-    for (size_t i = (size_t)blockIdx.x * 256 + threadIdx.x; i < n4; i += (size_t)gridDim.x * 256)
-      ((f32x4*)p.x)[i] = (i < n4p) ? ((const f32x4*)p.x_prompt)[i] : ((const f32x4*)p.x_sample)[i - n4p]; }
+    for (size_t i = (size_t)VB * 256 + tid(); i < n4; i += (size_t)NVB * 256)
+    { const f32x4 v = (i < n4p) ? ((const f32x4*)p.x_prompt)[i] : ((const f32x4*)p.x_sample)[i - n4p];
+      ((f32x4*)p.x)[i] = v; u32x2 pk = {pk2(v.x, v.y), pk2(v.z, v.w)}; ((u32x2*)(p.ws + OFF_XB))[i] = pk; } }
+  convert_job(p.mem_prompt, (bf16_t*)(p.ws + OFF_MEMB), (size_t)512 * 1024 / 4);
+  convert_job(p.mem_sample, (bf16_t*)(p.ws + OFF_MEMB) + (size_t)512 * 1024, (size_t)2048 * 1024 / 4);
   for (int l = 0; l < 2; ++l) {
     transpose_job(p.w_in + (size_t)l * 1024 * 2560, 1024, 2560, p.norm_mix_g + l * 1024, ((bf16_t*)(p.ws + OFF_WIN)) + (size_t)l * 2560 * 1024, smem);
     transpose_job(p.w_out + (size_t)l * 1024 * 1024, 1024, 1024, nullptr, ((bf16_t*)(p.ws + OFF_WOUT)) + (size_t)l * 1024 * 1024, smem);
@@ -466,96 +486,99 @@
   for (int j_ = blockIdx.x >> 3; j_ < (MT8) * (NT); j_ += nx_) { const int mt = (j_ / (NT)) * 8 + xcd_, nt = j_ % (NT);
 
 DI void phase_in_gemm(const Params& p, int l, unsigned char* smem) {
-  f32x16 acc[2][2];
-  { TILE_WALK(20, 80)
-    gemm_tile<true>(p.x + (size_t)mt * 128 * DM, DM, ((bf16_t*)(p.ws + OFF_WIN)) + ((size_t)l * 2560 + nt * 128) * 1024, 1024, smem, acc);
-    epi_bf16_scaled<IN_DIM>(acc, smem, ((bf16_t*)(p.ws + OFF_Z)) + (size_t)mt * 128 * IN_DIM + nt * 128);
+  f32x16 acc[4][2];
+  { TILE_WALK(10, 40)
+    gemm_tile<true>(((bf16_t*)(p.ws + OFF_XB)) + (size_t)mt * 256 * DM, DM, ((bf16_t*)(p.ws + OFF_WIN)) + ((size_t)l * 2560 + nt * 256) * 1024, 1024, smem, acc);
+    epi_bf16_scaled<IN_DIM>(acc, smem, ((bf16_t*)(p.ws + OFF_Z)) + (size_t)mt * 256 * IN_DIM + nt * 256);
   } }
   if (l == 0) {
-    for (int j = blockIdx.x; j < 20 * 8 * 2; j += gridDim.x) {
-      const int ll = j / 160, mt = (j % 160) >> 3, nt = j & 7, b = mt >> 1;
-      const float* A = (b < 2 ? p.mem_prompt + (size_t)b * 256 * DM : p.mem_sample + (size_t)(b - 2) * 256 * DM) + (size_t)(mt & 1) * 128 * DM;
-      gemm_tile<true>(A, DM, ((bf16_t*)(p.ws + OFF_WXKV)) + ((size_t)ll * 1024 + nt * 128) * 1024, 1024, smem, acc);
-      epi_bf16_scaled<1024>(acc, smem, ((bf16_t*)(p.ws + OFF_MEMKV)) + ((size_t)ll * 2560 + mt * 128) * 1024 + nt * 128);
+    for (int j = blockIdx.x; j < 10 * 4 * 2; j += gridDim.x) {
+      const int ll = j / 40, mt = (j % 40) >> 2, nt = j & 3;
+      gemm_tile<true>(((bf16_t*)(p.ws + OFF_MEMB)) + (size_t)mt * 256 * DM, DM, ((bf16_t*)(p.ws + OFF_WXKV)) + ((size_t)ll * 1024 + nt * 256) * 1024, 1024, smem, acc);
+      epi_bf16_scaled<1024>(acc, smem, ((bf16_t*)(p.ws + OFF_MEMKV)) + ((size_t)ll * 2560 + mt * 256) * 1024 + nt * 256);
     }
   }
 }
 DI void phase_out_gemm(const Params& p, int l, unsigned char* smem) {
-  f32x16 acc[2][2];
-  TILE_WALK(8, 80)
-    gemm_tile<false>(((bf16_t*)(p.ws + OFF_YMIX)) + (size_t)mt * 128 * DM, DM, ((bf16_t*)(p.ws + OFF_WOUT)) + ((size_t)l * 1024 + nt * 128) * 1024, 1024, smem, acc);
-    epi_resid(acc, smem, p.x + (size_t)mt * 128 * DM + nt * 128);
+  f32x16 acc[4][2];
+  TILE_WALK(4, 40)
+    gemm_tile<false>(((bf16_t*)(p.ws + OFF_YMIX)) + (size_t)mt * 256 * DM, DM, ((bf16_t*)(p.ws + OFF_WOUT)) + ((size_t)l * 1024 + nt * 256) * 1024, 1024, smem, acc);
+    epi_resid(acc, smem, p.x + (size_t)mt * 256 * DM + nt * 256, ((bf16_t*)(p.ws + OFF_XB)) + (size_t)mt * 256 * DM + nt * 256);
   }
 }
 DI void phase_xq_gemm(const Params& p, int l, unsigned char* smem) {
-  f32x16 acc[2][2];
-  TILE_WALK(4, 80)
-    gemm_tile<true>(p.x + (size_t)mt * 128 * DM, DM, ((bf16_t*)(p.ws + OFF_WXQ)) + ((size_t)l * 512 + nt * 128) * 1024, 1024, smem, acc);
-    epi_bf16_scaled<512>(acc, smem, ((bf16_t*)(p.ws + OFF_Q)) + (size_t)mt * 128 * 512 + nt * 128);
+  f32x16 acc[4][2];
+  TILE_WALK(2, 40)
+    gemm_tile<true>(((bf16_t*)(p.ws + OFF_XB)) + (size_t)mt * 256 * DM, DM, ((bf16_t*)(p.ws + OFF_WXQ)) + ((size_t)l * 512 + nt * 256) * 1024, 1024, smem, acc);
+    epi_bf16_scaled<512>(acc, smem, ((bf16_t*)(p.ws + OFF_Q)) + (size_t)mt * 256 * 512 + nt * 256);
   }
 }
 DI void phase_xo_gemm(const Params& p, int l, unsigned char* smem) {
-  f32x16 acc[2][2];
-  TILE_WALK(8, 80)
-    gemm_tile<false>(((bf16_t*)(p.ws + OFF_O)) + (size_t)mt * 128 * 512, 512, ((bf16_t*)(p.ws + OFF_WXO)) + ((size_t)l * 1024 + nt * 128) * 512, 512, smem, acc);
-    epi_resid(acc, smem, p.x + (size_t)mt * 128 * DM + nt * 128);
+  f32x16 acc[4][2];
+  TILE_WALK(4, 40)
+    gemm_tile<false>(((bf16_t*)(p.ws + OFF_O)) + (size_t)mt * 256 * 512, 512, ((bf16_t*)(p.ws + OFF_WXO)) + ((size_t)l * 1024 + nt * 256) * 512, 512, smem, acc);
+    epi_resid(acc, smem, p.x + (size_t)mt * 256 * DM + nt * 256, ((bf16_t*)(p.ws + OFF_XB)) + (size_t)mt * 256 * DM + nt * 256);
   }
 }
 DI void phase_peer_q(const Params& p, int l, unsigned char* smem) {
-  f32x16 acc[2][2];
-  const int t = tid(), lane = t & 63, wid = t >> 6, wm = wid >> 1, wn = wid & 1, r = lane & 31, h = lane >> 5;
+  f32x16 acc[4][2];
   const float* rs = (const float*)(smem + SMEM_RSTD);
-  bf16_t* Qs = (bf16_t*)smem; bf16_t* SKs = Qs + 128 * 136;
-  TILE_WALK(16, 80)
-    gemm_tile<true>(p.x + (size_t)mt * 128 * DM, DM, ((bf16_t*)(p.ws + OFF_WPQ)) + ((size_t)l * 2048 + nt * 128) * 1024, 1024, smem, acc);
-#pragma unroll
-    for (int mi = 0; mi < 2; ++mi)
-#pragma unroll
-      for (int i = 0; i < 16; ++i) {
-        const int row = 64 * wm + 32 * mi + crow(i, h);
-        const float sc = rs[row];
-#pragma unroll
-        for (int ni = 0; ni < 2; ++ni) Qs[row * 136 + 64 * wn + 32 * ni + r] = bf1(acc[mi][ni][i] * sc);
+  bf16_t* Qs = (bf16_t*)smem;
+  TILE_WALK(8, 40)
+    gemm_tile<true>(((bf16_t*)(p.ws + OFF_XB)) + (size_t)mt * 256 * DM, DM, ((bf16_t*)(p.ws + OFF_WPQ)) + ((size_t)l * 2048 + nt * 256) * 1024, 1024, smem, acc);
+    const int t = tid512(), lane = t & 63, wid = t >> 6, wm = wid >> 2, wn = wid & 3, r = lane & 31, h = lane >> 5;
+    {
+      bf16_t* qw = Qs + (128 * wm + 4 * h) * 264 + 64 * wn + r;
+      const float* rsw = rs + 128 * wm + 4 * h;
+#pragma unroll
+      for (int mi = 0; mi < 4; ++mi)
+#pragma unroll
+        for (int i = 0; i < 16; ++i) {
+          const int rowc = 32 * mi + (i & 3) + 8 * (i >> 2);
+          const float sc = rsw[rowc];
+#pragma unroll
+          for (int ni = 0; ni < 2; ++ni) qw[rowc * 264 + 32 * ni] = bf1(acc[mi][ni][i] * sc);
+        }
+    }
+    __syncthreads();
+#pragma unroll 1
+    for (int pp = 0; pp < 2; ++pp) {
+      const bf16_t* sk = ((bf16_t*)(p.ws + OFF_SUBK)) + ((size_t)(l * 16 + nt * 2 + pp) * 128) * 128 + r * 128 + 8 * h;
+      f32x16 sc[4];
+#pragma unroll
+      for (int n4 = 0; n4 < 4; ++n4)
+#pragma unroll
+        for (int i = 0; i < 16; ++i) sc[n4][i] = 0.f;
+#pragma unroll 2
+      for (int ks = 0; ks < 8; ++ks) {
+        const bf16x8 bq = *(const bf16x8*)(Qs + (32 * wid + r) * 264 + 128 * pp + 16 * ks + 8 * h);
+#pragma unroll
+        for (int n4 = 0; n4 < 4; ++n4) { const bf16x8 a = *(const bf16x8*)(sk + (32 * n4) * 128 + 16 * ks); sc[n4] = MFMA32(a, bq, sc[n4]); }
       }
-    { const bf16_t* sk = ((bf16_t*)(p.ws + OFF_SUBK)) + ((size_t)(l * 16 + nt) * 128) * 128;
-#pragma unroll
-      for (int i = 0; i < 8; ++i) { const int row = (t >> 4) + 16 * i, c8 = t & 15; *(u32x4*)(SKs + row * 136 + 8 * c8) = *(const u32x4*)(sk + row * 128 + 8 * c8); } }
-    __syncthreads();
-    f32x16 sc[4];
-#pragma unroll
-    for (int n4 = 0; n4 < 4; ++n4)
-#pragma unroll
-      for (int i = 0; i < 16; ++i) sc[n4][i] = 0.f;
-#pragma unroll 2
-    for (int ks = 0; ks < 8; ++ks) {
-      const bf16x8 bq = *(const bf16x8*)(Qs + (32 * wid + r) * 136 + 16 * ks + 8 * h);
-#pragma unroll
-      for (int n4 = 0; n4 < 4; ++n4) { const bf16x8 a = *(const bf16x8*)(SKs + (32 * n4 + r) * 136 + 16 * ks + 8 * h); sc[n4] = MFMA32(a, bq, sc[n4]); }
-    }
-    __syncthreads();
-#pragma unroll
-    for (int n4 = 0; n4 < 4; ++n4)
-#pragma unroll
-      for (int i = 0; i < 16; ++i) sc[n4][i] = __uint_as_float((__float_as_uint(sc[n4][i]) & ~127u) | (unsigned)(32 * n4 + crow(i, h)));
-    float res[16];
-#pragma unroll
-    for (int rd = 0; rd < 16; ++rd) {
-      float mx = -INFINITY;
 #pragma unroll
       for (int n4 = 0; n4 < 4; ++n4)
 #pragma unroll
-        for (int i = 0; i < 16; ++i) mx = fmaxf(mx, sc[n4][i]);
-      const float M = fmaxf(mx, xor32(mx, lane));
-      res[rd] = M;
-#pragma unroll
-      for (int n4 = 0; n4 < 4; ++n4)
-#pragma unroll
-        for (int i = 0; i < 16; ++i) sc[n4][i] = (sc[n4][i] == M) ? -INFINITY : sc[n4][i];
-    }
-    if (h == 0) {
-      float* dst = ((float*)(p.ws + OFF_TOPS)) + (((size_t)mt * 128 + 32 * wid + r) * 16 + nt) * 16;
-#pragma unroll
-      for (int g = 0; g < 4; ++g) { f32x4 v = {res[4 * g], res[4 * g + 1], res[4 * g + 2], res[4 * g + 3]}; *(f32x4*)(dst + 4 * g) = v; }
+        for (int i = 0; i < 16; ++i) sc[n4][i] = __uint_as_float((__float_as_uint(sc[n4][i]) & ~127u) | (unsigned)(32 * n4 + crow(i, h)));
+      float res[16];
+#pragma unroll
+      for (int rd = 0; rd < 16; ++rd) {
+        float mx = -INFINITY;
+#pragma unroll
+        for (int n4 = 0; n4 < 4; ++n4)
+#pragma unroll
+          for (int i = 0; i < 16; ++i) mx = fmaxf(mx, sc[n4][i]);
+        const float M = fmaxf(mx, xor32(mx, lane));
+        res[rd] = M;
+#pragma unroll
+        for (int n4 = 0; n4 < 4; ++n4)
+#pragma unroll
+          for (int i = 0; i < 16; ++i) sc[n4][i] = (sc[n4][i] == M) ? -INFINITY : sc[n4][i];
+      }
+      if (h == 0) {
+        float* dst = ((float*)(p.ws + OFF_TOPS)) + (((size_t)mt * 256 + 32 * wid + r) * 16 + nt * 2 + pp) * 16;
+#pragma unroll
+        for (int g = 0; g < 4; ++g) { f32x4 v = {res[4 * g], res[4 * g + 1], res[4 * g + 2], res[4 * g + 3]}; *(f32x4*)(dst + 4 * g) = v; }
+      }
     }
   }
 }
@@ -580,7 +603,7 @@
   const unsigned char* pv = (const unsigned char*)(p.ws + OFF_PV) + (size_t)l * 16384 * 1024 + 16 * lane;
   const float* gf = p.norm_ffn_g + l * 1024 + 16 * lane;
   const int pr = PAIRTAB[lane], ci = pr >> 4, cj = pr & 15;
-  for (int tok = blockIdx.x * 4 + wid; tok < T; tok += gridDim.x * 4) {
+  for (int tok = VB * 4 + wid; tok < T; tok += NVB * 4) {
     float* xr = p.x + (size_t)tok * DM + 16 * lane;
     float xn[16], out[16];
     {
@@ -657,77 +680,52 @@
     }
 #pragma unroll
     for (int k = 0; k < 4; ++k) *(f32x4*)(xr + 4 * k) = xo[k];
-  }
-}
-
-DI void run_phase(const Params& p, int ph, unsigned char* smem) {
-  if (ph == 0) { phase_prologue(p, smem); return; }
-  const int l = (ph - 1) >> 3, s = (ph - 1) & 7;
-  switch (s) {
-    case 0: phase_in_gemm(p, l, smem); break;
-    case 1:
-      for (int it = blockIdx.x; it < 3840; it += gridDim.x) na_item(p, l, it, smem);
-      for (int it = blockIdx.x; it < 3840; it += gridDim.x) swa_item(p, l, it, smem);
-      for (int it = blockIdx.x; it < 10240; it += gridDim.x) conv_item(p, l, it);
-      break;
-    case 2: phase_out_gemm(p, l, smem); break;
-    case 3: phase_xq_gemm(p, l, smem); break;
-    case 4: for (int it = blockIdx.x; it < 2560; it += gridDim.x) xattn_item(p, l, it, smem); break;
-    case 5: phase_xo_gemm(p, l, smem); break;
-    case 6: phase_peer_q(p, l, smem); break;
-    case 7: phase_peer_experts(p, l, l == 1); break;
-  }
-}
-#if ONE_LAUNCH
+    if (!last) {
+      bf16_t* xb = (bf16_t*)(p.ws + OFF_XB) + (size_t)tok * DM + 16 * lane;
+      u32x4 b0 = {pk2(xo[0].x, xo[0].y), pk2(xo[0].z, xo[0].w), pk2(xo[1].x, xo[1].y), pk2(xo[1].z, xo[1].w)};
+      u32x4 b1 = {pk2(xo[2].x, xo[2].y), pk2(xo[2].z, xo[2].w), pk2(xo[3].x, xo[3].y), pk2(xo[3].z, xo[3].w)};
+      *(u32x4*)xb = b0; *(u32x4*)(xb + 8) = b1;
+    }
+  }
+}
+
 template <int L>
-DI void run_layer(const Params& p, unsigned char* smem, cg::grid_group& grid) {
-  phase_in_gemm(p, L, smem); grid.sync();
-  for (int it = blockIdx.x; it < 3840; it += gridDim.x) na_item(p, L, it, smem);
-  for (int it = blockIdx.x; it < 3840; it += gridDim.x) swa_item(p, L, it, smem);
-  for (int it = blockIdx.x; it < 10240; it += gridDim.x) conv_item(p, L, it);
+DI void run_layer(const Params& p, unsigned char* smem, unsigned char* vsm, cg::grid_group& grid) {
+  phase_in_gemm(p, L, smem);
+  grid.sync();
+  for (int it = VB; it < 3840; it += NVB) na_item(p, L, it, vsm);
+  for (int it = VB; it < 3840; it += NVB) swa_item(p, L, it, vsm);
+  for (int it = VB; it < 10240; it += NVB) conv_item(p, L, it);
   grid.sync();
   phase_out_gemm(p, L, smem); grid.sync();
-  phase_xq_gemm(p, L, smem); grid.sync();
-  for (int it = blockIdx.x; it < 2560; it += gridDim.x) xattn_item(p, L, it, smem);
+  phase_xq_gemm(p, L, smem);
+  grid.sync();
+  for (int it = VB; it < 2560; it += NVB) xattn_item(p, L, it, vsm);
   grid.sync();
   phase_xo_gemm(p, L, smem); grid.sync();
-  phase_peer_q(p, L, smem); grid.sync();
+  phase_peer_q(p, L, smem);
+  grid.sync();
   phase_peer_experts(p, L, L == 1);
 }
-__global__ void __launch_bounds__(256, 2) fwd(Params p) {
+__global__ void __launch_bounds__(512, 2) fwd(Params p) {
   __shared__ __attribute__((aligned(16))) unsigned char smem[SMEM_BYTES];
+  unsigned char* vsm = smem + VHALF * VSMEM;
   cg::grid_group grid = cg::this_grid();
-  phase_prologue(p, smem); grid.sync();
-  run_layer<0>(p, smem, grid); grid.sync();
-  run_layer<1>(p, smem, grid);
-}
-#else
-#define DK(name, body) __global__ void __launch_bounds__(256, 2) name(Params p, int l) { __shared__ __attribute__((aligned(16))) unsigned char smem[SMEM_BYTES]; body; }
-DK(k_prologue, phase_prologue(p, smem))
-DK(k_in_gemm, phase_in_gemm(p, l, smem))
-DK(k_na, for (int it = blockIdx.x; it < 3840; it += gridDim.x) na_item(p, l, it, smem))
-DK(k_swa, for (int it = blockIdx.x; it < 3840; it += gridDim.x) swa_item(p, l, it, smem))
-DK(k_conv, for (int it = blockIdx.x; it < 10240; it += gridDim.x) conv_item(p, l, it))
-DK(k_out_gemm, phase_out_gemm(p, l, smem))
-DK(k_xq_gemm, phase_xq_gemm(p, l, smem))
-DK(k_xattn, for (int it = blockIdx.x; it < 2560; it += gridDim.x) xattn_item(p, l, it, smem))
-DK(k_xo_gemm, phase_xo_gemm(p, l, smem))
-DK(k_peer_q, phase_peer_q(p, l, smem))
-DK(k_peer_e, phase_peer_experts(p, l, l == 1))
-#endif
+  phase_prologue(p, vsm);
+  grid.sync();
+  run_layer<0>(p, smem, vsm, grid); grid.sync();
+  run_layer<1>(p, smem, vsm, grid);
+}
 
 extern "C" void kernel_launch(void* const* d_in, const int* in_sizes, int n_in, void* d_out, int out_size, void* d_ws, size_t ws_size, hipStream_t stream) {
   static int grid_blocks = 0;
   if (!grid_blocks) {
-    int dev = 0, cus = 0, per_cu = 2;
+    int dev = 0, cus = 0, per_cu = 1;
     (void)hipGetDevice(&dev);
     (void)hipDeviceGetAttribute(&cus, hipDeviceAttributeMultiprocessorCount, dev);
-#if ONE_LAUNCH
-    (void)hipOccupancyMaxActiveBlocksPerMultiprocessor(&per_cu, fwd, 256, 0);
-#endif
-    if (per_cu > 2) per_cu = 2;
+    (void)hipOccupancyMaxActiveBlocksPerMultiprocessor(&per_cu, fwd, 512, 0);
     if (per_cu < 1) per_cu = 1;
-    grid_blocks = cus * per_cu;
+    grid_blocks = cus;
     grid_blocks -= grid_blocks % 8;
   }
   Params p{};
@@ -739,24 +737,7 @@
   p.x = (float*)d_out;
   p.ws = (unsigned char*)d_ws;
   if (WS_NEED > ws_size) { fprintf(stderr, "workspace too small: need %zu have %zu\n", (size_t)WS_NEED, ws_size); return; }
-#if ONE_LAUNCH
   void* args[] = {&p};
-  hipError_t e = hipLaunchCooperativeKernel((void*)fwd, dim3(grid_blocks), dim3(256), args, 0, stream);
+  hipError_t e = hipLaunchCooperativeKernel((void*)fwd, dim3(grid_blocks), dim3(512), args, 0, stream);
   if (e != hipSuccess) fprintf(stderr, "cooperative launch failed: %s (grid %d)\n", hipGetErrorString(e), grid_blocks);
-#else
-  const dim3 g(grid_blocks), b(256);
-  k_prologue<<<g, b, 0, stream>>>(p, 0);
-  for (int l = 0; l < 2; ++l) {
-    k_in_gemm<<<g, b, 0, stream>>>(p, l);
-    k_na<<<g, b, 0, stream>>>(p, l);
-    k_swa<<<g, b, 0, stream>>>(p, l);
-    k_conv<<<g, b, 0, stream>>>(p, l);
-    k_out_gemm<<<g, b, 0, stream>>>(p, l);
-    k_xq_gemm<<<g, b, 0, stream>>>(p, l);
-    k_xattn<<<g, b, 0, stream>>>(p, l);
-    k_xo_gemm<<<g, b, 0, stream>>>(p, l);
-    k_peer_q<<<g, b, 0, stream>>>(p, l);
-    k_peer_e<<<g, b, 0, stream>>>(p, l);
-  }
-#endif
-}
+}
```

After: 11.65 ms. 1.06x faster.
